# Optimization experiments

Measured on AMD Instinct MI355X. Metric: run time of the kernel, lower is better.

Reference implementation:

```python
"""Hybrid bidirectional encoder trunk: 2 layers with sandwich RMSNorm.

Layer 0 (even): one combined input projection D_MODEL -> 1536 columns split into
  mixer A (chunked gMLP spatial gating, 4 head groups x 128 ch, u/v halves) and
  mixer B (multi-scale centred mean pooling minus identity, 4 channel groups x 128 ch,
  windows 2/4/8/16), outputs concatenated (1024) -> one output projection.
Layer 1 (odd): mixer C, gated short convolution y = W_out(B * conv3(C * h)).
Every layer is followed by a dense SwiGLU FFN. Each sub-layer: x + RMSNorm_post(f(RMSNorm_pre(x))).

Inputs:  x_prompt (BATCH, SEQ, D_MODEL), x_sample (DEC_BATCH, DEC_SEQ, D_MODEL), weights.
Outputs: (y_prompt (BATCH, SEQ, D_MODEL), y_sample (DEC_BATCH, DEC_SEQ, D_MODEL)).
"""
import jax, jax.numpy as jnp
from jax import lax

D_MODEL = 1024
BATCH = 8
SEQ = 4096
DEPTH = 2
DEC_BATCH = 4
DEC_SEQ = 4096

CHUNK = 128
A_HEADS = 4
A_HEAD_DIM = 128
A_WIDTH = A_HEADS * A_HEAD_DIM
B_WINDOWS = (2, 4, 8, 16)
B_GROUPS = len(B_WINDOWS)
B_GROUP_DIM = 128
B_WIDTH = B_GROUPS * B_GROUP_DIM
AB_IN = 2 * A_WIDTH + B_WIDTH
AB_OUT = A_WIDTH + B_WIDTH
C_WIDTH = D_MODEL
CONV_W = 3
D_FF = -(-8 * D_MODEL // (3 * 256)) * 256
N_AB_LAYERS = (DEPTH + 1) // 2
N_C_LAYERS = DEPTH // 2
EPS = 1e-6


def rmsnorm(x, g):
    xf = x.astype(jnp.float32)
    y = xf * lax.rsqrt(jnp.mean(xf * xf, axis=-1, keepdims=True) + EPS)
    return (y * g.astype(jnp.float32)).astype(x.dtype)


def chunk_spatial_gate(u, v, g_v, w_s, b_s):
    bn, s, _ = v.shape
    n_c = s // CHUNK
    vf = v.reshape(bn, n_c, CHUNK, A_HEADS, A_HEAD_DIM).astype(jnp.float32)
    mu = jnp.mean(vf, axis=-1, keepdims=True)
    var = jnp.mean(jnp.square(vf - mu), axis=-1, keepdims=True)
    vn = ((vf - mu) * lax.rsqrt(var + EPS) * g_v.reshape(A_HEADS, A_HEAD_DIM).astype(jnp.float32)).astype(v.dtype)
    mixed = jnp.einsum('hpq,bcqhd->bcphd', w_s, vn) + jnp.transpose(b_s)[:, :, None]
    return u * mixed.reshape(bn, s, A_WIDTH)


def multiscale_pool(z, w_pool, pool_scale):
    s = z.shape[1]
    pos = jnp.arange(s)
    outs = []
    for gi, w in enumerate(B_WINDOWS):
        h = w // 2
        zg = z[..., gi * B_GROUP_DIM:(gi + 1) * B_GROUP_DIM].astype(jnp.float32)
        cs = jnp.cumsum(jnp.pad(zg, ((0, 0), (h + 1, h), (0, 0))), axis=1)
        win_sum = cs[:, w:w + s] - cs[:, 0:s]
        count = (jnp.minimum(pos + h, s) - jnp.maximum(pos - h, 0)).astype(jnp.float32)
        r = (win_sum / count[None, :, None] - zg).astype(z.dtype)
        outs.append(jnp.einsum('bsc,cd->bsd', r, w_pool[gi]))
    return jnp.concatenate(outs, axis=-1) * pool_scale


def mixer_ab(x, w_in, g_v, w_s, b_s, w_pool, pool_scale, w_out):
    hcomb = jnp.einsum('bsd,de->bse', x, w_in)
    u = jax.nn.gelu(hcomb[..., :A_WIDTH])
    v = jax.nn.gelu(hcomb[..., A_WIDTH:2 * A_WIDTH])
    z = hcomb[..., 2 * A_WIDTH:]
    a = chunk_spatial_gate(u, v, g_v, w_s, b_s)
    b = multiscale_pool(z, w_pool, pool_scale)
    return jnp.einsum('bse,ed->bsd', jnp.concatenate([a, b], axis=-1), w_out)


def mixer_c(x, w_in, conv_w, w_out):
    s = x.shape[1]
    hcomb = jnp.einsum('bsd,de->bse', x, w_in)
    gate_b = hcomb[..., :C_WIDTH]
    gate_c = hcomb[..., C_WIDTH:2 * C_WIDTH]
    hv = hcomb[..., 2 * C_WIDTH:]
    t = jnp.pad(gate_c * hv, ((0, 0), (1, 1), (0, 0)))
    conv = t[:, 0:s] * conv_w[0] + t[:, 1:s + 1] * conv_w[1] + t[:, 2:s + 2] * conv_w[2]
    return jnp.einsum('bse,ed->bsd', gate_b * conv, w_out)


def swiglu(x, w_gate, w_up, w_down):
    hg = jnp.einsum('bsd,df->bsf', x, w_gate)
    hu = jnp.einsum('bsd,df->bsf', x, w_up)
    return jnp.einsum('bsf,fd->bsd', jax.nn.silu(hg) * hu, w_down)


def trunk(x, norm_g, ab_w_in, ab_v_norm_g, ab_w_spatial, ab_b_spatial, ab_w_pool,
          ab_pool_scale, ab_w_out, c_w_in, c_conv_w, c_w_out, ffn_w_gate, ffn_w_up, ffn_w_down):
    for layer in range(DEPTH):
        g = norm_g[layer]
        h = rmsnorm(x, g[0])
        i = layer // 2
        if layer % 2 == 0:
            h = mixer_ab(h, ab_w_in[i], ab_v_norm_g[i], ab_w_spatial[i], ab_b_spatial[i],
                         ab_w_pool[i], ab_pool_scale[i], ab_w_out[i])
        else:
            h = mixer_c(h, c_w_in[i], c_conv_w[i], c_w_out[i])
        x = x + rmsnorm(h, g[1])
        h = swiglu(rmsnorm(x, g[2]), ffn_w_gate[layer], ffn_w_up[layer], ffn_w_down[layer])
        x = x + rmsnorm(h, g[3])
    return x


def setup_inputs(seed: int = 0) -> dict:
    key = jax.random.key(seed)
    ks = jax.random.split(key, 17)
    f32 = jnp.float32
    nrm = lambda k, shape, scale: jax.random.normal(k, shape, f32) * scale
    return {
        "x_prompt": jax.random.normal(ks[0], (BATCH, SEQ, D_MODEL), f32),
        "x_sample": jax.random.normal(ks[1], (DEC_BATCH, DEC_SEQ, D_MODEL), f32),
        "norm_g": 1.0 + nrm(ks[2], (DEPTH, 4, D_MODEL), 0.02),
        "ab_w_in": nrm(ks[3], (N_AB_LAYERS, D_MODEL, AB_IN), D_MODEL ** -0.5),
        "ab_v_norm_g": 1.0 + nrm(ks[4], (N_AB_LAYERS, A_WIDTH), 0.02),
        "ab_w_spatial": nrm(ks[5], (N_AB_LAYERS, A_HEADS, CHUNK, CHUNK), CHUNK ** -0.5),
        "ab_b_spatial": 1.0 + nrm(ks[6], (N_AB_LAYERS, A_HEADS, CHUNK), 0.02),
        "ab_w_pool": nrm(ks[7], (N_AB_LAYERS, B_GROUPS, B_GROUP_DIM, B_GROUP_DIM), B_GROUP_DIM ** -0.5),
        "ab_pool_scale": 1.0 + nrm(ks[8], (N_AB_LAYERS, B_WIDTH), 0.02),
        "ab_w_out": nrm(ks[9], (N_AB_LAYERS, AB_OUT, D_MODEL), AB_OUT ** -0.5),
        "c_w_in": nrm(ks[10], (N_C_LAYERS, D_MODEL, 3 * C_WIDTH), D_MODEL ** -0.5),
        "c_conv_w": nrm(ks[11], (N_C_LAYERS, CONV_W, C_WIDTH), CONV_W ** -0.5),
        "c_w_out": nrm(ks[12], (N_C_LAYERS, C_WIDTH, D_MODEL), C_WIDTH ** -0.5),
        "ffn_w_gate": nrm(ks[13], (DEPTH, D_MODEL, D_FF), D_MODEL ** -0.5),
        "ffn_w_up": nrm(ks[14], (DEPTH, D_MODEL, D_FF), D_MODEL ** -0.5),
        "ffn_w_down": nrm(ks[15], (DEPTH, D_FF, D_MODEL), D_FF ** -0.5),
    }


def reference(x_prompt, x_sample, norm_g, ab_w_in, ab_v_norm_g, ab_w_spatial, ab_b_spatial,
              ab_w_pool, ab_pool_scale, ab_w_out, c_w_in, c_conv_w, c_w_out,
              ffn_w_gate, ffn_w_up, ffn_w_down):
    y_prompt = trunk(x_prompt, norm_g, ab_w_in, ab_v_norm_g, ab_w_spatial, ab_b_spatial, ab_w_pool,
                     ab_pool_scale, ab_w_out, c_w_in, c_conv_w, c_w_out, ffn_w_gate, ffn_w_up, ffn_w_down)
    y_sample = trunk(x_sample, norm_g, ab_w_in, ab_v_norm_g, ab_w_spatial, ab_b_spatial, ab_w_pool,
                     ab_pool_scale, ab_w_out, c_w_in, c_conv_w, c_w_out, ffn_w_gate, ffn_w_up, ffn_w_down)
    return (y_prompt, y_sample)
```

## Files before the change

kernel.hip:

```cpp
#include <hip/hip_runtime.h>
#include <hip/hip_cooperative_groups.h>
#include <cstdio>
#include <cstdint>
namespace cg = cooperative_groups;

namespace pg8 {
#define PG8_LAS __attribute__((address_space(3)))
typedef unsigned short bf16_t;
typedef short bf16x8 __attribute__((ext_vector_type(8)));
typedef float f32x4 __attribute__((ext_vector_type(4)));
typedef unsigned u32x4 __attribute__((ext_vector_type(4)));
typedef unsigned u32x2 __attribute__((ext_vector_type(2)));
constexpr int BM = 256, BK = 64, HALF = 128, HTB = HALF * BK * 2  , STAGE_BYTES = 8 * HTB, NXCD = 8, WGM = 8;

__host__ __device__ __forceinline__ int lds_byte(int r, int c) { const int st = (r >> 4) * 2 + (c >> 5), rr = r & 15, cc = c & 31, ob = rr * 64 + cc * 2; return st * 1024 + (ob ^ (((ob >> 9) & 1) << 5)); }
__host__ __device__ __forceinline__ void stage_rc(int b, int& R, int& C) { const int st = b / 1024, sb = b % 1024, swz = sb ^ (((sb >> 9) & 1) << 5); R = (st >> 1) * 16 + swz / 64; C = (st & 1) * 32 + (swz % 64) / 2; }
__host__ __device__ __forceinline__ int perm32(int rho) { const int n = rho >> 4, i = rho & 15; return 8 * (i >> 2) + 4 * n + (i & 3); }

struct Unit { int pm, pn; };
struct Gemm { const bf16_t* A; const bf16_t* Bt; int M, N, K; };

struct StaticOrder {
    int nM, nN, nwg, G, c;
    __host__ __device__ void init(int M, int N, int G_, int c_) { nM = M / BM; nN = N / BM; nwg = nM * nN; G = G_; c = c_; }
    __host__ __device__ bool next(int i, Unit& u) const {
        const long L = (long)i * G + c; if (L >= nwg) return false;
        int wgid = (int)L; { const int q = nwg / NXCD, r = nwg % NXCD, xcd = wgid % NXCD, off = wgid / NXCD; wgid = (xcd < r ? xcd * (q + 1) : r * (q + 1) + (xcd - r) * q) + off; }
        const int nig = WGM * nN, gid = wgid / nig, fm = gid * WGM, gsz = (nM - fm) < WGM ? (nM - fm) : WGM;
        u.pm = fm + ((wgid % nig) % gsz); u.pn = (wgid % nig) / gsz; return true;
    }
    __device__ __forceinline__ void a_ready(const Unit&) const {}
    __device__ __forceinline__ void done(const Unit&) const {}
};

__device__ __forceinline__ unsigned cvt_pk_bf16(float lo, float hi) { unsigned r; asm volatile("v_cvt_pk_bf16_f32 %0, %1, %2" : "=v"(r) : "v"(lo), "v"(hi)); return r; }
__device__ __forceinline__ u32x4 pack8(const f32x4 v0, const f32x4 v1) { u32x4 w; w.x = cvt_pk_bf16(v0[0], v0[1]); w.y = cvt_pk_bf16(v0[2], v0[3]); w.z = cvt_pk_bf16(v1[0], v1[1]); w.w = cvt_pk_bf16(v1[2], v1[3]); return w; }
__device__ __forceinline__ float gelu_tanh(float x) { const float t = x * (1.0f + 0.044715f * x * x) * (-2.302208198f); return x * __builtin_amdgcn_rcpf(1.0f + __builtin_amdgcn_exp2f(t)); }
__device__ __forceinline__ float silu_f(float x) { return x * __builtin_amdgcn_rcpf(1.0f + __builtin_amdgcn_exp2f(x * (-1.4426950409f))); }
__device__ __forceinline__ f32x4 gelu4(const f32x4 v) { return (f32x4){gelu_tanh(v[0]), gelu_tanh(v[1]), gelu_tanh(v[2]), gelu_tanh(v[3])}; }
__device__ __forceinline__ f32x4 silu4(const f32x4 v) { return (f32x4){silu_f(v[0]), silu_f(v[1]), silu_f(v[2]), silu_f(v[3])}; }

struct EpiAct {
    static constexpr bool PERM = true, AFTER_DRAIN = false;
    bf16_t* O; int ldc; int n_act;
    __device__ __forceinline__ void operator()(const f32x4 (&acc)[2][2][4][2], const Unit& u, int wr, int wc, int fr, int fq) const {
        const int row0 = u.pm * BM + wr * 64 + fr, col0 = u.pn * BM + wc * 32 + 8 * fq; const bool act = u.pn < n_act;
#pragma unroll
        for (int ai = 0; ai < 2; ++ai)
#pragma unroll
            for (int m = 0; m < 4; ++m) { bf16_t* rowp = O + (size_t)(row0 + ai * HALF + m * 16) * ldc + col0;
#pragma unroll
                for (int bj = 0; bj < 2; ++bj) { f32x4 v0 = acc[ai][bj][m][0], v1 = acc[ai][bj][m][1];
                    if (act) { v0 = gelu4(v0); v1 = gelu4(v1); }
                    *(u32x4*)(rowp + bj * HALF) = pack8(v0, v1); } }
    }
};
struct EpiStats {
    static constexpr bool PERM = true, AFTER_DRAIN = false;
    bf16_t* O; float* part;
    __device__ __forceinline__ void operator()(const f32x4 (&acc)[2][2][4][2], const Unit& u, int wr, int wc, int fr, int fq) const {
        const int row0 = u.pm * BM + wr * 64 + fr, col0 = u.pn * BM + wc * 32 + 8 * fq;
#pragma unroll
        for (int ai = 0; ai < 2; ++ai)
#pragma unroll
            for (int m = 0; m < 4; ++m) { const int row = row0 + ai * HALF + m * 16; bf16_t* rowp = O + (size_t)row * 1024 + col0; float s = 0.f;
#pragma unroll
                for (int bj = 0; bj < 2; ++bj) { const f32x4 v0 = acc[ai][bj][m][0], v1 = acc[ai][bj][m][1];
                    s += (v0[0] * v0[0] + v0[1] * v0[1]) + (v0[2] * v0[2] + v0[3] * v0[3]) + (v1[0] * v1[0] + v1[1] * v1[1]) + (v1[2] * v1[2] + v1[3] * v1[3]);
                    *(u32x4*)(rowp + bj * HALF) = pack8(v0, v1); }
                s += __shfl_xor(s, 16); s += __shfl_xor(s, 32);
                if (fq == 0) part[(size_t)row * 16 + u.pn * 4 + wc] = s; }
    }
};
struct EpiSwiglu {
    static constexpr bool PERM = true, AFTER_DRAIN = false;
    bf16_t* O; int ldc; bool dry;
    __device__ __forceinline__ void operator()(const f32x4 (&acc)[2][2][4][2], const Unit& u, int wr, int wc, int fr, int fq) const {
        const int row0 = u.pm * BM + wr * 64 + fr, col0 = u.pn * HALF + wc * 32 + 8 * fq;
        if (dry) { if (acc[0][0][0][0][0] == 1.2345e-30f) O[0] = 0; return; }
#pragma unroll
        for (int ai = 0; ai < 2; ++ai)
#pragma unroll
            for (int m = 0; m < 4; ++m) { bf16_t* rowp = O + (size_t)(row0 + ai * HALF + m * 16) * ldc + col0;
                const f32x4 v0 = silu4(acc[ai][0][m][0]) * acc[ai][1][m][0], v1 = silu4(acc[ai][0][m][1]) * acc[ai][1][m][1];
                *(u32x4*)rowp = pack8(v0, v1); }
    }
};
struct EpiMulSplit {
    static constexpr bool PERM = true, AFTER_DRAIN = false;
    bf16_t* T; bf16_t* GB;
    __device__ __forceinline__ void operator()(const f32x4 (&acc)[2][2][4][2], const Unit& u, int wr, int wc, int fr, int fq) const {
        const int row0 = u.pm * BM + wr * 64 + fr;
        if (u.pn < 8) { const int col0 = u.pn * HALF + wc * 32 + 8 * fq;
#pragma unroll
            for (int ai = 0; ai < 2; ++ai)
#pragma unroll
                for (int m = 0; m < 4; ++m) { bf16_t* rowp = T + (size_t)(row0 + ai * HALF + m * 16) * 1024 + col0;
                    *(u32x4*)rowp = pack8(acc[ai][0][m][0] * acc[ai][1][m][0], acc[ai][0][m][1] * acc[ai][1][m][1]); }
        } else { const int col0 = (u.pn - 8) * BM + wc * 32 + 8 * fq;
#pragma unroll
            for (int ai = 0; ai < 2; ++ai)
#pragma unroll
                for (int m = 0; m < 4; ++m) { bf16_t* rowp = GB + (size_t)(row0 + ai * HALF + m * 16) * 1024 + col0;
#pragma unroll
                    for (int bj = 0; bj < 2; ++bj) *(u32x4*)(rowp + bj * HALF) = pack8(acc[ai][bj][m][0], acc[ai][bj][m][1]); }
        }
    }
};

template <class Epi, class Sched, bool ALIGN_EPI = false, bool SP2 = false>
__device__ __forceinline__ void gemm_phase(PG8_LAS unsigned char* lds, const Gemm g, const Sched& S, const Epi& E) {
    const int tid = threadIdx.x, wid = __builtin_amdgcn_readfirstlane(tid >> 6), lane = tid & 63, wr = wid >> 2, wc = wid & 3, fr = lane & 15, fq = lane >> 4;
    const int K = g.K, nt = K / BK;
    unsigned voffA[2], voffB[2];
#pragma unroll
    for (int i = 0; i < 2; ++i) { int R, C; stage_rc(tid * 16 + i * 8192, R, C); const int Rb = Epi::PERM ? ((R & ~31) + perm32(R & 31)) : R;
        voffA[i] = (unsigned)(R * K + C) * 2u; voffB[i] = (unsigned)(Rb * K + C) * 2u; }
    const size_t kstep = (size_t)(BK * 2);
    const size_t hstep = (size_t)HALF * K * 2;
    const size_t tstep = 2 * hstep;
    const unsigned ldsw = (unsigned)wid * 1024u;
    const int aoff = lds_byte(wr * 64 + fr, fq * 8), boff = lds_byte(wc * 32 + fr, fq * 8);
#define PG8_SA(b, h) (((b) * 2 + (h)) * HTB)
#define PG8_SB(b, h) ((4 + (b) * 2 + (h)) * HTB)
#define PG8_STAGE(bufoff, gbase, voff) do { _Pragma("unroll") for (int _i = 0; _i < 2; ++_i) \
        __builtin_amdgcn_global_load_lds((const unsigned*)((const char*)(gbase) + (voff)[_i]), (PG8_LAS unsigned*)(lds + (bufoff) + ldsw + _i * 8192), 16, 0, 0); } while (0)
#define PG8_LDA(dst, b, h) do { _Pragma("unroll") for (int m = 0; m < 4; ++m) _Pragma("unroll") for (int k = 0; k < 2; ++k) dst[m][k] = *(const PG8_LAS bf16x8*)(lds + PG8_SA(b, h) + aoff + m * 2048 + k * 1024); } while (0)
#define PG8_LDB(dst, b, h) do { _Pragma("unroll") for (int n = 0; n < 2; ++n) _Pragma("unroll") for (int k = 0; k < 2; ++k) dst[n][k] = *(const PG8_LAS bf16x8*)(lds + PG8_SB(b, h) + boff + n * 2048 + k * 1024); } while (0)
#define PG8_MMA(ai, bj, At, Bt) do { __builtin_amdgcn_s_setprio(1); _Pragma("unroll") for (int m = 0; m < 4; ++m) _Pragma("unroll") for (int n = 0; n < 2; ++n) _Pragma("unroll") for (int k = 0; k < 2; ++k) \
        acc[ai][bj][m][n] = __builtin_amdgcn_mfma_f32_16x16x32_bf16(Bt[n][k], At[m][k], acc[ai][bj][m][n], 0, 0, 0); __builtin_amdgcn_s_setprio(0); } while (0)
#define PG8_WAIT_V(n) asm volatile("s_waitcnt vmcnt(" #n ")" ::: "memory")
#define PG8_WAIT_L(n) asm volatile("s_waitcnt lgkmcnt(" #n ")" ::: "memory")
#define PG8_BAR __builtin_amdgcn_s_barrier()
#define PG8_SCHED __builtin_amdgcn_sched_barrier(0)
    Unit cur, nxt; int ui = 0;
    if (!S.next(0, cur)) return;
    f32x4 acc[2][2][4][2];
#pragma unroll
    for (int a = 0; a < 2; ++a)
#pragma unroll
        for (int b = 0; b < 2; ++b)
#pragma unroll
            for (int m = 0; m < 4; ++m)
#pragma unroll
                for (int n = 0; n < 2; ++n) acc[a][b][m][n] = (f32x4){0.f, 0.f, 0.f, 0.f};
    bf16x8 At[4][2], B0[2][2], B1[2][2];
    const char* cA = (const char*)g.A + (size_t)cur.pm * tstep; const char* cB = (const char*)g.Bt + (size_t)cur.pn * tstep;
    S.a_ready(cur);
    if constexpr (SP2) {
        PG8_STAGE(PG8_SB(0, 0), cB, voffB); PG8_STAGE(PG8_SB(0, 1), cB + hstep, voffB); PG8_STAGE(PG8_SA(0, 0), cA, voffA); PG8_STAGE(PG8_SA(0, 1), cA + hstep, voffA);
        if (wr == 1) PG8_BAR;
        PG8_WAIT_V(2); PG8_BAR;
        PG8_STAGE(PG8_SB(1, 0), cB + kstep, voffB); PG8_STAGE(PG8_SA(1, 0), cA + kstep, voffA); PG8_STAGE(PG8_SB(1, 1), cB + hstep + kstep, voffB);
        PG8_WAIT_V(6); PG8_BAR;
    } else {
        PG8_STAGE(PG8_SB(0, 0), cB, voffB); PG8_STAGE(PG8_SA(0, 0), cA, voffA); PG8_STAGE(PG8_SB(0, 1), cB + hstep, voffB); PG8_STAGE(PG8_SA(0, 1), cA + hstep, voffA);
        if (wr == 1) PG8_BAR;
        PG8_WAIT_V(4); PG8_BAR;
        PG8_STAGE(PG8_SB(1, 0), cB + kstep, voffB); PG8_STAGE(PG8_SA(1, 0), cA + kstep, voffA); PG8_STAGE(PG8_SB(1, 1), cB + hstep + kstep, voffB);
        PG8_WAIT_V(6); PG8_BAR;
    }
    for (;;) {
        const bool has_next = S.next(ui + 1, nxt);
        const char* nA = has_next ? (const char*)g.A + (size_t)nxt.pm * tstep : cA; const char* nB = has_next ? (const char*)g.Bt + (size_t)nxt.pn * tstep : cB;
        for (int t = 0; t < nt; t += 2) {
            const bool last = (t == nt - 2);
            const char* a1 = cA + (size_t)(t + 1) * kstep;
            const char* a2 = last ? nA : cA + (size_t)(t + 2) * kstep; const char* b2 = last ? nB : cB + (size_t)(t + 2) * kstep;
            const char* a3 = a2 + kstep; const char* b3 = b2 + kstep;
            if (last && has_next) S.a_ready(nxt);
            if constexpr (SP2) {
            PG8_LDB(B0, 0, 0); PG8_LDB(B1, 0, 1); PG8_SCHED; PG8_LDA(At, 0, 0); PG8_STAGE(PG8_SA(1, 1), a1 + hstep, voffA);
            PG8_WAIT_V(8); PG8_WAIT_L(0); PG8_BAR; PG8_MMA(0, 0, At, B0); PG8_MMA(0, 1, At, B1); PG8_BAR; PG8_SCHED;
            PG8_LDA(At, 0, 1); PG8_STAGE(PG8_SB(0, 0), b2, voffB); PG8_STAGE(PG8_SB(0, 1), b2 + hstep, voffB); PG8_STAGE(PG8_SA(0, 0), a2, voffA);
            PG8_WAIT_V(8); PG8_WAIT_L(0); PG8_BAR; PG8_MMA(1, 0, At, B0); PG8_MMA(1, 1, At, B1); PG8_BAR; PG8_SCHED;
            PG8_LDB(B0, 1, 0); PG8_LDB(B1, 1, 1); PG8_SCHED; PG8_LDA(At, 1, 0); PG8_STAGE(PG8_SA(0, 1), a2 + hstep, voffA);
            PG8_WAIT_V(8); PG8_WAIT_L(0); PG8_BAR; PG8_MMA(0, 0, At, B0); PG8_MMA(0, 1, At, B1); PG8_BAR; PG8_SCHED;
            PG8_LDA(At, 1, 1); PG8_STAGE(PG8_SB(1, 0), b3, voffB); PG8_STAGE(PG8_SB(1, 1), b3 + hstep, voffB); PG8_STAGE(PG8_SA(1, 0), a3, voffA);
            PG8_WAIT_V(8); PG8_WAIT_L(0); PG8_BAR; PG8_MMA(1, 0, At, B0); PG8_MMA(1, 1, At, B1); PG8_BAR; PG8_SCHED;
            } else {
            PG8_LDB(B0, 0, 0); PG8_SCHED; PG8_LDA(At, 0, 0); PG8_STAGE(PG8_SA(1, 1), a1 + hstep, voffA);
            PG8_WAIT_L(8); PG8_BAR; PG8_WAIT_L(0); PG8_MMA(0, 0, At, B0); PG8_BAR; PG8_SCHED;
            PG8_LDB(B1, 0, 1); PG8_STAGE(PG8_SB(0, 0), b2, voffB);
            PG8_BAR; PG8_WAIT_L(0); PG8_MMA(0, 1, At, B1); PG8_BAR;
            PG8_LDA(At, 0, 1); PG8_STAGE(PG8_SA(0, 0), a2, voffA);
            PG8_BAR; PG8_WAIT_L(0); PG8_MMA(1, 0, At, B0); PG8_BAR; PG8_SCHED;
            PG8_STAGE(PG8_SB(0, 1), b2 + hstep, voffB);
            PG8_WAIT_V(6); PG8_BAR; PG8_MMA(1, 1, At, B1); PG8_BAR;
            PG8_LDB(B0, 1, 0); PG8_SCHED; PG8_LDA(At, 1, 0); PG8_STAGE(PG8_SA(0, 1), a2 + hstep, voffA);
            PG8_WAIT_L(8); PG8_BAR; PG8_WAIT_L(0); PG8_MMA(0, 0, At, B0); PG8_BAR; PG8_SCHED;
            PG8_LDB(B1, 1, 1); PG8_STAGE(PG8_SB(1, 0), b3, voffB);
            PG8_BAR; PG8_WAIT_L(0); PG8_MMA(0, 1, At, B1); PG8_BAR;
            PG8_LDA(At, 1, 1); PG8_STAGE(PG8_SA(1, 0), a3, voffA);
            PG8_BAR; PG8_WAIT_L(0); PG8_MMA(1, 0, At, B0); PG8_BAR; PG8_SCHED;
            PG8_STAGE(PG8_SB(1, 1), b3 + hstep, voffB);
            PG8_WAIT_V(6); PG8_BAR; PG8_MMA(1, 1, At, B1); PG8_BAR;
            }
        }
        if constexpr (ALIGN_EPI) { if (wr == 0) PG8_BAR; }
        if constexpr (!Epi::AFTER_DRAIN) { E(acc, cur, wr, wc, fr, fq); S.done(cur); }
        if (!has_next) break;
#pragma unroll
        for (int a = 0; a < 2; ++a)
#pragma unroll
            for (int b = 0; b < 2; ++b)
#pragma unroll
                for (int m = 0; m < 4; ++m)
#pragma unroll
                    for (int n = 0; n < 2; ++n) acc[a][b][m][n] = (f32x4){0.f, 0.f, 0.f, 0.f};
        cur = nxt; cA = nA; cB = nB; ++ui;
        if constexpr (ALIGN_EPI) { if (wr == 1) PG8_BAR; }
    }
    PG8_WAIT_V(0);
    if constexpr (!ALIGN_EPI) { if (wr == 0) PG8_BAR; }
    PG8_BAR;
#undef PG8_SA
#undef PG8_SB
#undef PG8_STAGE
#undef PG8_LDA
#undef PG8_LDB
#undef PG8_MMA
#undef PG8_WAIT_V
#undef PG8_WAIT_L
#undef PG8_BAR
#undef PG8_SCHED
}
}

constexpr int D = 1024, SEQ = 4096, MP = 8 * SEQ, MS = 4 * SEQ, M = MP + MS;
constexpr int AB_IN = 1536, FF = 2816, CIN = 3072;
constexpr float EPS = 1e-6f;
constexpr int NWAVES = 8, NTHR = 512;

constexpr size_t MiB = 1u << 20;
constexpr size_t WS_WSB = 1 * MiB, WS_WPT = 1 * MiB + 128 * 1024;
constexpr size_t WS_W1 = 2 * MiB, WS_WO0 = 5 * MiB, WS_WGU0 = 7 * MiB, WS_WD0 = 18 * MiB, WS_WCI = 24 * MiB, WS_WCO = 30 * MiB, WS_WGU1 = 32 * MiB, WS_WD1 = 43 * MiB;
constexpr size_t WS_RINV = 48 * MiB + 512 * 1024;
constexpr size_t WS_PART = 49 * MiB;
constexpr size_t WS_HF = 52 * MiB;
constexpr size_t WS_HC = WS_HF, WS_T = WS_HF, WS_GB = WS_HF + 96 * MiB;
constexpr size_t WS_HN = 316 * MiB;
constexpr size_t WS_MB = 412 * MiB;
constexpr size_t WS_END = 508 * MiB;
static_assert(WS_WD1 + (size_t)D * FF * 2 <= WS_RINV && WS_RINV + (size_t)M * 4 <= WS_PART && WS_PART + (size_t)M * 64 <= WS_HF && WS_HF + (size_t)M * FF * 2 <= WS_HN && WS_HN + (size_t)M * D * 2 <= WS_MB && WS_MB + (size_t)M * D * 2 <= WS_END, "d_ws map");
static_assert(WS_HC + (size_t)M * AB_IN * 2 <= WS_HN && WS_GB + (size_t)M * D * 2 <= WS_HN, "overlay map");

constexpr int LDS_BYTES = 147456;

#define LAS __attribute__((address_space(3)))
typedef unsigned short bf16;
typedef float f32x4 __attribute__((ext_vector_type(4)));
typedef unsigned u32x4 __attribute__((ext_vector_type(4)));
typedef unsigned u32x2 __attribute__((ext_vector_type(2)));
typedef short bf16x8 __attribute__((ext_vector_type(8)));
#define LDS_WAIT() asm volatile("s_waitcnt lgkmcnt(0)" ::: "memory")
__device__ __forceinline__ unsigned f2bf(float f) { unsigned u = __builtin_bit_cast(unsigned, f); return (u + 0x7fffu + ((u >> 16) & 1u)) >> 16; }
__device__ __forceinline__ unsigned pk2(float lo, float hi) { return f2bf(lo) | (f2bf(hi) << 16); }
__device__ __forceinline__ float bflo(unsigned u) { return __uint_as_float(u << 16); }
__device__ __forceinline__ float bfhi(unsigned u) { return __uint_as_float(u & 0xffff0000u); }
__device__ __forceinline__ float wave_sum(float v) {
#pragma unroll
    for (int o = 1; o < 64; o <<= 1) v += __shfl_xor(v, o);
    return v;
}


#define XB_TMO      128
#define XB_XCNT(j)  (256  + 64 * (j))
#define XB_XSUB(j)  (1280 + 64 * (j))
#define XB_XGEN(j)  (2304 + 64 * (j))
#define XB_TOP      3328
#define XB_TOPGEN   3392
#define XCD_BAR_WORDS 3456
#define XB_SPIN_CAP (1u << 18)
__device__ __forceinline__ unsigned xb_ld(unsigned* p)              { return __hip_atomic_load(p, __ATOMIC_RELAXED, __HIP_MEMORY_SCOPE_AGENT); }
__device__ __forceinline__ unsigned xb_add(unsigned* p, unsigned v) { return __hip_atomic_fetch_add(p, v, __ATOMIC_RELAXED, __HIP_MEMORY_SCOPE_AGENT); }
__device__ __forceinline__ unsigned xb_xcc_id() { return (unsigned)__builtin_amdgcn_s_getreg((3 << 11) | 20) & 0xFu; }
#define XB_SPIN(cond, bar) do { unsigned _sp = 0; while (cond) { __builtin_amdgcn_s_sleep(1); \
    if ((++_sp & 255u) == 0u) { if (xb_ld(&(bar)[XB_TMO])) break; if (_sp > XB_SPIN_CAP) { atomicAdd(&(bar)[XB_TMO], 1u); break; } } } } while (0)
struct XcdBarrier { unsigned* bar; unsigned x; volatile LAS unsigned* st; };
__device__ __forceinline__ XcdBarrier xcd_barrier_post(unsigned* bar, volatile LAS unsigned* st) {
    XcdBarrier b; b.bar = bar; b.x = xb_xcc_id(); b.st = st;
    if (threadIdx.x == 0) (void)xb_add(&bar[XB_XCNT(b.x)], 1u);
    return b;
}
__device__ __forceinline__ void xcd_barrier_complete(unsigned* bar, unsigned x, unsigned& nloc, unsigned& nx) {
    const unsigned G = gridDim.x * gridDim.y * gridDim.z;
    unsigned sum, cnt, mine, sp = 0u;
    for (;;) {
        sum = 0u; cnt = 0u; mine = 0u;
#pragma unroll
        for (unsigned j = 0; j < 16; ++j) { const unsigned c = xb_ld(&bar[XB_XCNT(j)]); sum += c; cnt += (c > 0u) ? 1u : 0u; mine = (j == x) ? c : mine; }
        if (sum == G) break;
        __builtin_amdgcn_s_sleep(1);
        if ((++sp & 255u) == 0u) { if (xb_ld(&bar[XB_TMO])) break; if (sp > XB_SPIN_CAP) { atomicAdd(&bar[XB_TMO], 1u); break; } }
    }
    nloc = mine > 0u ? mine : 1u; nx = cnt > 0u ? cnt : 1u;
}
__device__ __forceinline__ void xcd_barrier(const XcdBarrier& b) {
    asm volatile("s_waitcnt vmcnt(0)" ::: "memory");
    __syncthreads();
    if (threadIdx.x == 0) {
        unsigned* bar = b.bar;
        __builtin_amdgcn_s_waitcnt(0);
        unsigned nloc = b.st[0], nx = b.st[1];
        if (nloc == 0u) { xcd_barrier_complete(bar, b.x, nloc, nx); b.st[0] = nloc; b.st[1] = nx; }
        const unsigned old = xb_add(&bar[XB_XSUB(b.x)], 1u);
        const unsigned gen = old / nloc;
        if (old + 1u == (gen + 1u) * nloc) {
            __builtin_amdgcn_fence(__ATOMIC_RELEASE, "agent");
            asm volatile("s_waitcnt vmcnt(0)" ::: "memory");
            const unsigned og = xb_add(&bar[XB_TOP], 1u);
            const unsigned tg = og / nx;
            if (og + 1u == (tg + 1u) * nx) xb_add(&bar[XB_TOPGEN], 1u);
            else XB_SPIN(xb_ld(&bar[XB_TOPGEN]) == tg, bar);
            __builtin_amdgcn_fence(__ATOMIC_ACQUIRE, "agent");
            xb_add(&bar[XB_XGEN(b.x)], 1u);
            asm volatile("s_waitcnt vmcnt(0)" ::: "memory");
        } else {
            XB_SPIN(xb_ld(&bar[XB_XGEN(b.x)]) == gen, bar);
            __builtin_amdgcn_fence(__ATOMIC_ACQUIRE, "agent");
            asm volatile("s_waitcnt vmcnt(0)" ::: "memory");
        }
    }
    __syncthreads();
}

struct Frame {
    LAS unsigned char* lds;
    int tid, lane, wave, G;
    const float* in[16]; float* out; unsigned char* ws;
};

__device__ __forceinline__ int map_row(int mode, int n0) {
    if (mode == 0) return n0;
    if (mode == 1) return 256 * (n0 >> 7) + (n0 & 127);
    if (mode == 2) return 256 * (n0 >> 7) + 128 + (n0 & 127);
    if (n0 < 1024) return 2048 + n0;
    if (n0 < 2048) { const int j = n0 - 1024; return 256 * (j >> 7) + (j & 127); }
    { const int j = n0 - 2048; return 256 * (j >> 7) + 128 + (j & 127); }
}
__device__ __forceinline__ void p0_transpose_item(const float* W, int K, int N, bf16* WT, int mode, LAS float* scr, int item, int lane) {
    const int nblk = N / 32, kb = item / nblk, nb = item % nblk, k0 = 64 * kb, n0 = 32 * nb; const int drow0 = map_row(mode, n0);
#pragma unroll 8
    for (int i = 0; i < 32; ++i) { const int kk = 2 * i + (lane >> 5); scr[kk * 33 + (lane & 31)] = W[(size_t)(k0 + kk) * N + n0 + (lane & 31)]; }
    LDS_WAIT(); asm volatile("" ::: "memory");
    const int c = lane & 7;
#pragma unroll
    for (int j = 0; j < 4; ++j) { const int n = (lane >> 3) + 8 * j; const LAS float* s = scr + (8 * c) * 33 + n;
        u32x4 o; o.x = pk2(s[0 * 33], s[1 * 33]); o.y = pk2(s[2 * 33], s[3 * 33]); o.z = pk2(s[4 * 33], s[5 * 33]); o.w = pk2(s[6 * 33], s[7 * 33]);
        *(u32x4*)(WT + (size_t)(drow0 + n) * K + k0 + 8 * c) = o; }
    LDS_WAIT(); asm volatile("" ::: "memory");
}

template <int MODE>
__device__ __forceinline__ void norm_phase(const Frame& F, const float* gold, const float* gpost, const float* gpre) {
    const int lane = F.lane, c0 = 8 * lane; const int gw = blockIdx.x * NWAVES + F.wave, NGW = F.G * NWAVES;
    const bf16* MBp = (const bf16*)(F.ws + WS_MB); const float* part = (const float*)(F.ws + WS_PART); bf16* HN = (bf16*)(F.ws + WS_HN); float* RINV = (float*)(F.ws + WS_RINV);
    f32x4 gp[4], gn[4], go[4];
#pragma unroll
    for (int j = 0; j < 4; ++j) { const int c = c0 + (j >> 1) * 512 + (j & 1) * 4;
        gp[j] = (MODE != 0) ? *(const f32x4*)(gpost + c) : (f32x4){0.f, 0.f, 0.f, 0.f};
        gn[j] = (MODE != 3) ? *(const f32x4*)(gpre + c) : (f32x4){0.f, 0.f, 0.f, 0.f};
        if (MODE >= 2) { const f32x4 t = *(const f32x4*)(gold + c); go[j] = (f32x4){1.0f / t[0], 1.0f / t[1], 1.0f / t[2], 1.0f / t[3]}; } else go[j] = (f32x4){0.f, 0.f, 0.f, 0.f}; }
    for (int row = gw; row < M; row += NGW) {
        f32x4 x[4];
        if (MODE <= 1) {
            const float* xr = row < MP ? F.in[0] + (size_t)row * D : F.in[1] + (size_t)(row - MP) * D;
#pragma unroll
            for (int j = 0; j < 4; ++j) x[j] = *(const f32x4*)(xr + c0 + (j >> 1) * 512 + (j & 1) * 4);
        } else {
            const bf16* hr = HN + (size_t)row * D; const float ri = RINV[row];
            const u32x4 h0 = *(const u32x4*)(hr + c0), h1 = *(const u32x4*)(hr + 512 + c0);
            x[0] = (f32x4){bflo(h0.x), bfhi(h0.x), bflo(h0.y), bfhi(h0.y)} * ri * go[0];
            x[1] = (f32x4){bflo(h0.z), bfhi(h0.z), bflo(h0.w), bfhi(h0.w)} * ri * go[1];
            x[2] = (f32x4){bflo(h1.x), bfhi(h1.x), bflo(h1.y), bfhi(h1.y)} * ri * go[2];
            x[3] = (f32x4){bflo(h1.z), bfhi(h1.z), bflo(h1.w), bfhi(h1.w)} * ri * go[3];
        }
        if (MODE != 0) {
            const bf16* mr = MBp + (size_t)row * D;
            const u32x4 m0 = *(const u32x4*)(mr + c0), m1 = *(const u32x4*)(mr + 512 + c0);
            const float ps = lane < 16 ? part[(size_t)row * 16 + lane] : 0.f;
            const float rstd = 1.0f / sqrtf(wave_sum(ps) * (1.0f / D) + EPS);
            x[0] += (f32x4){bflo(m0.x), bfhi(m0.x), bflo(m0.y), bfhi(m0.y)} * rstd * gp[0];
            x[1] += (f32x4){bflo(m0.z), bfhi(m0.z), bflo(m0.w), bfhi(m0.w)} * rstd * gp[1];
            x[2] += (f32x4){bflo(m1.x), bfhi(m1.x), bflo(m1.y), bfhi(m1.y)} * rstd * gp[2];
            x[3] += (f32x4){bflo(m1.z), bfhi(m1.z), bflo(m1.w), bfhi(m1.w)} * rstd * gp[3];
        }
        if (MODE == 3) {
            float* orow = F.out + (size_t)row * D;
#pragma unroll
            for (int j = 0; j < 4; ++j) *(f32x4*)(orow + c0 + (j >> 1) * 512 + (j & 1) * 4) = x[j];
        } else {
            float s2 = 0.f;
#pragma unroll
            for (int j = 0; j < 4; ++j) s2 += (x[j][0] * x[j][0] + x[j][1] * x[j][1]) + (x[j][2] * x[j][2] + x[j][3] * x[j][3]);
            const float rinv = sqrtf(wave_sum(s2) * (1.0f / D) + EPS), r2 = 1.0f / rinv;
            if (MODE != 0 && lane == 0) RINV[row] = rinv;
            bf16* hr = HN + (size_t)row * D;
#pragma unroll
            for (int h = 0; h < 2; ++h) { const f32x4 a = x[2 * h] * r2 * gn[2 * h], b = x[2 * h + 1] * r2 * gn[2 * h + 1];
                u32x4 o; o.x = pk2(a[0], a[1]); o.y = pk2(a[2], a[3]); o.z = pk2(b[0], b[1]); o.w = pk2(b[2], b[3]);
                *(u32x4*)(hr + c0 + h * 512) = o; }
        }
    }
}

__device__ __forceinline__ void p0_prologue(const Frame& F) {
    LAS float* scr = (LAS float*)(F.lds + F.wave * 16384);
    const int gw = blockIdx.x * NWAVES + F.wave, NGW = F.G * NWAVES;
    constexpr int I_W1 = 16 * 48, I_SQ = 16 * 32, I_GU = 16 * 88, I_DN = 44 * 32, I_CI = 16 * 96;
    constexpr int NITEMS = I_W1 + I_SQ + 2 * (2 * I_GU + I_DN) + I_CI + I_SQ;
    for (int it = gw; it < NITEMS; it += NGW) {
        int r = it; const float* W; int K, N, mode; size_t off;
        if (r < I_W1) { W = F.in[3]; K = D; N = AB_IN; mode = 0; off = WS_W1; }
        else if ((r -= I_W1) < I_SQ) { W = F.in[9]; K = D; N = D; mode = 0; off = WS_WO0; }
        else if ((r -= I_SQ) < I_GU) { W = F.in[13]; K = D; N = FF; mode = 1; off = WS_WGU0; }
        else if ((r -= I_GU) < I_GU) { W = F.in[14]; K = D; N = FF; mode = 2; off = WS_WGU0; }
        else if ((r -= I_GU) < I_DN) { W = F.in[15]; K = FF; N = D; mode = 0; off = WS_WD0; }
        else if ((r -= I_DN) < I_CI) { W = F.in[10]; K = D; N = CIN; mode = 3; off = WS_WCI; }
        else if ((r -= I_CI) < I_SQ) { W = F.in[12]; K = D; N = D; mode = 0; off = WS_WCO; }
        else if ((r -= I_SQ) < I_GU) { W = F.in[13] + (size_t)D * FF; K = D; N = FF; mode = 1; off = WS_WGU1; }
        else if ((r -= I_GU) < I_GU) { W = F.in[14] + (size_t)D * FF; K = D; N = FF; mode = 2; off = WS_WGU1; }
        else { r -= I_GU; W = F.in[15] + (size_t)D * FF; K = FF; N = D; mode = 0; off = WS_WD1; }
        p0_transpose_item(W, K, N, (bf16*)(F.ws + off), mode, scr, r, F.lane);
    }
    bf16* WSB = (bf16*)(F.ws + WS_WSB); bf16* WPT = (bf16*)(F.ws + WS_WPT);
    for (int i = blockIdx.x * NTHR + F.tid; i < 65536; i += F.G * NTHR) {
        WSB[i] = (bf16)f2bf(F.in[5][i]);
        const int g = i >> 14, d = (i >> 7) & 127, c = i & 127;
        WPT[i] = (bf16)f2bf(F.in[7][(g * 128 + c) * 128 + d]);
    }
    norm_phase<0>(F, nullptr, nullptr, F.in[2]);
}

constexpr int MXS = 272;
__device__ __forceinline__ void mm128(const LAS unsigned char* X, const LAS unsigned char* Y, int w, int fr, int fq, f32x4 (&acc)[8]) {
#pragma unroll
    for (int db = 0; db < 8; ++db) acc[db] = (f32x4){0.f, 0.f, 0.f, 0.f};
#pragma unroll
    for (int ks = 0; ks < 4; ++ks) {
        const bf16x8 yb = *(const LAS bf16x8*)(Y + (16 * w + fr) * MXS + ks * 64 + fq * 16);
#pragma unroll
        for (int db = 0; db < 8; ++db) { const bf16x8 xa = *(const LAS bf16x8*)(X + (db * 16 + fr) * MXS + ks * 64 + fq * 16);
            acc[db] = __builtin_amdgcn_mfma_f32_16x16x32_bf16(xa, yb, acc[db], 0, 0, 0); }
    }
}
__device__ __forceinline__ void mixer_phase(const Frame& F) {
    LAS unsigned char* X = F.lds; LAS unsigned char* Y = F.lds + 128 * MXS; LAS unsigned char* Z = F.lds + 256 * MXS;
    const int tid = F.tid, lane = F.lane, w = F.wave, fr = lane & 15, fq = lane >> 4;
    const bf16* HC = (const bf16*)(F.ws + WS_HC); bf16* AB = (bf16*)(F.ws + WS_HN);
    const bf16* WSB = (const bf16*)(F.ws + WS_WSB); const bf16* WPT = (const bf16*)(F.ws + WS_WPT);
    const float* gv = F.in[4]; const float* bs = F.in[6]; const float* psc = F.in[8];
    for (int idx = blockIdx.x; idx < (M / 128) * 8; idx += F.G) {
        const int chunk = idx >> 3, sub = idx & 7, r0 = chunk * 128;
        if (sub < 4) {
            const int h = sub;
#pragma unroll
            for (int i = 0; i < 4; ++i) { const int pc = tid + i * NTHR, row = pc >> 4, c16 = pc & 15;
                *(LAS u32x4*)(Y + row * MXS + c16 * 16) = *(const u32x4*)(WSB + (h * 128 + row) * 128 + c16 * 8); }
            { const int row = tid >> 2, seg = tid & 3; const bf16* vp = HC + (size_t)(r0 + row) * AB_IN + 512 + h * 128 + seg * 32;
              float v[32];
#pragma unroll
              for (int i = 0; i < 4; ++i) { const u32x4 rw = *(const u32x4*)(vp + 8 * i);
                  v[8 * i + 0] = bflo(rw.x); v[8 * i + 1] = bfhi(rw.x); v[8 * i + 2] = bflo(rw.y); v[8 * i + 3] = bfhi(rw.y);
                  v[8 * i + 4] = bflo(rw.z); v[8 * i + 5] = bfhi(rw.z); v[8 * i + 6] = bflo(rw.w); v[8 * i + 7] = bfhi(rw.w); }
              float s = 0.f;
#pragma unroll
              for (int e = 0; e < 32; ++e) s += v[e];
              s += __shfl_xor(s, 1); s += __shfl_xor(s, 2); const float mu = s * (1.0f / 128.0f);
              float q = 0.f;
#pragma unroll
              for (int e = 0; e < 32; ++e) { v[e] -= mu; q += v[e] * v[e]; }
              q += __shfl_xor(q, 1); q += __shfl_xor(q, 2); const float rstd = 1.0f / sqrtf(q * (1.0f / 128.0f) + EPS);
              const float* gvp = gv + h * 128 + seg * 32;
#pragma unroll
              for (int e4 = 0; e4 < 8; ++e4) { const f32x4 g4 = *(const f32x4*)(gvp + 4 * e4);
#pragma unroll
                  for (int e = 0; e < 4; ++e) { const int d = seg * 32 + 4 * e4 + e;
                      *(LAS unsigned short*)(X + d * MXS + row * 2) = (unsigned short)f2bf(v[4 * e4 + e] * rstd * g4[e]); } }
            }
            __syncthreads();
            f32x4 acc[8]; mm128(X, Y, w, fr, fq, acc);
            const int p = 16 * w + fr; const float bias = bs[h * 128 + p];
            const bf16* up = HC + (size_t)(r0 + p) * AB_IN + h * 128 + fq * 4; bf16* op = AB + (size_t)(r0 + p) * D + h * 128 + fq * 4;
#pragma unroll
            for (int db = 0; db < 8; ++db) { const u32x2 uu = *(const u32x2*)(up + db * 16);
                u32x2 o; o.x = pk2(bflo(uu.x) * (acc[db][0] + bias), bfhi(uu.x) * (acc[db][1] + bias)); o.y = pk2(bflo(uu.y) * (acc[db][2] + bias), bfhi(uu.y) * (acc[db][3] + bias));
                *(u32x2*)(op + db * 16) = o; }
            __syncthreads();
        } else {
            const int gi = sub - 4, hh = 1 << gi; const int pos0 = r0 & (SEQ - 1);
#pragma unroll
            for (int i = 0; i < 4; ++i) { const int pc = tid + i * NTHR, row = pc >> 4, c16 = pc & 15;
                *(LAS u32x4*)(X + row * MXS + c16 * 16) = *(const u32x4*)(WPT + (gi * 128 + row) * 128 + c16 * 8); }
            for (int pc = tid; pc < 144 * 16; pc += NTHR) { const int zr = pc >> 4, c16 = pc & 15, pos = pos0 + zr - 8;
                u32x4 val = (u32x4){0u, 0u, 0u, 0u};
                if (pos >= 0 && pos < SEQ) val = *(const u32x4*)(HC + (size_t)(r0 + zr - 8) * AB_IN + 1024 + gi * 128 + c16 * 8);
                *(LAS u32x4*)(Z + zr * MXS + c16 * 16) = val; }
            __syncthreads();
            { const int i = tid >> 2, seg = tid & 3, pos = pos0 + i;
              const int hi = (pos + hh < SEQ) ? pos + hh : SEQ, lo = (pos - hh > 0) ? pos - hh : 0; const float inv = 1.0f / (float)(hi - lo);
#pragma unroll
              for (int gq = 0; gq < 4; ++gq) { const int cb = (seg * 32 + gq * 8) * 2;
                  float s[8];
#pragma unroll
                  for (int e = 0; e < 8; ++e) s[e] = 0.f;
                  for (int j = -hh; j < hh; ++j) { const u32x4 rw = *(const LAS u32x4*)(Z + (i + 8 + j) * MXS + cb);
                      s[0] += bflo(rw.x); s[1] += bfhi(rw.x); s[2] += bflo(rw.y); s[3] += bfhi(rw.y); s[4] += bflo(rw.z); s[5] += bfhi(rw.z); s[6] += bflo(rw.w); s[7] += bfhi(rw.w); }
                  const u32x4 zc = *(const LAS u32x4*)(Z + (i + 8) * MXS + cb);
                  u32x4 o; o.x = pk2(s[0] * inv - bflo(zc.x), s[1] * inv - bfhi(zc.x)); o.y = pk2(s[2] * inv - bflo(zc.y), s[3] * inv - bfhi(zc.y));
                  o.z = pk2(s[4] * inv - bflo(zc.z), s[5] * inv - bfhi(zc.z)); o.w = pk2(s[6] * inv - bflo(zc.w), s[7] * inv - bfhi(zc.w));
                  *(LAS u32x4*)(Y + i * MXS + cb) = o; }
            }
            __syncthreads();
            f32x4 acc[8]; mm128(X, Y, w, fr, fq, acc);
            const int i = 16 * w + fr; const float* pp = psc + gi * 128 + fq * 4; bf16* op = AB + (size_t)(r0 + i) * D + 512 + gi * 128 + fq * 4;
#pragma unroll
            for (int db = 0; db < 8; ++db) { const f32x4 sc = *(const f32x4*)(pp + db * 16); const f32x4 r = acc[db] * sc;
                u32x2 o; o.x = pk2(r[0], r[1]); o.y = pk2(r[2], r[3]); *(u32x2*)(op + db * 16) = o; }
            __syncthreads();
        }
    }
}

__device__ __forceinline__ void conv_phase(const Frame& F) {
    const bf16* T = (const bf16*)(F.ws + WS_T); const bf16* GB = (const bf16*)(F.ws + WS_GB); bf16* CV = (bf16*)(F.ws + WS_GB);
    const float* cw = F.in[11];
    for (int item = blockIdx.x * NTHR + F.tid; item < M * 128; item += F.G * NTHR) {
        const int row = item >> 7, c8 = (item & 127) * 8, pos = row & (SEQ - 1);
        const size_t o = (size_t)row * D + c8;
        const u32x4 z4 = (u32x4){0u, 0u, 0u, 0u};
        const u32x4 t1 = *(const u32x4*)(T + o), t0 = pos > 0 ? *(const u32x4*)(T + o - D) : z4, t2 = pos < SEQ - 1 ? *(const u32x4*)(T + o + D) : z4, gb = *(const u32x4*)(GB + o);
        const f32x4 w0a = *(const f32x4*)(cw + c8), w0b = *(const f32x4*)(cw + c8 + 4), w1a = *(const f32x4*)(cw + D + c8), w1b = *(const f32x4*)(cw + D + c8 + 4),
                    w2a = *(const f32x4*)(cw + 2 * D + c8), w2b = *(const f32x4*)(cw + 2 * D + c8 + 4);
        const f32x4 a0 = (f32x4){bflo(t0.x), bfhi(t0.x), bflo(t0.y), bfhi(t0.y)}, b0 = (f32x4){bflo(t0.z), bfhi(t0.z), bflo(t0.w), bfhi(t0.w)};
        const f32x4 a1 = (f32x4){bflo(t1.x), bfhi(t1.x), bflo(t1.y), bfhi(t1.y)}, b1 = (f32x4){bflo(t1.z), bfhi(t1.z), bflo(t1.w), bfhi(t1.w)};
        const f32x4 a2 = (f32x4){bflo(t2.x), bfhi(t2.x), bflo(t2.y), bfhi(t2.y)}, b2 = (f32x4){bflo(t2.z), bfhi(t2.z), bflo(t2.w), bfhi(t2.w)};
        const f32x4 ga = (f32x4){bflo(gb.x), bfhi(gb.x), bflo(gb.y), bfhi(gb.y)}, gbb = (f32x4){bflo(gb.z), bfhi(gb.z), bflo(gb.w), bfhi(gb.w)};
        const f32x4 ra = ga * (a0 * w0a + a1 * w1a + a2 * w2a), rb = gbb * (b0 * w0b + b1 * w1b + b2 * w2b);
        u32x4 ov; ov.x = pk2(ra[0], ra[1]); ov.y = pk2(ra[2], ra[3]); ov.z = pk2(rb[0], rb[1]); ov.w = pk2(rb[2], rb[3]);
        *(u32x4*)(CV + o) = ov;
    }
}

struct Args { const float* in[16]; float* out; unsigned char* ws; };
__global__ void __launch_bounds__(NTHR, 2) mk_fwd(Args args) {
    extern __shared__ __attribute__((aligned(16))) unsigned char lds_raw[];
    cg::grid_group grid = cg::this_grid();
    Frame F;
    F.lds = (LAS unsigned char*)lds_raw;
    F.tid = threadIdx.x; F.lane = F.tid & 63; F.wave = __builtin_amdgcn_readfirstlane(F.tid >> 6); F.G = gridDim.x;
#pragma unroll
    for (int i = 0; i < 16; ++i) F.in[i] = args.in[i];
    F.out = args.out; F.ws = args.ws;
    unsigned char* ws = args.ws;
    bf16* HN = (bf16*)(ws + WS_HN); bf16* MB = (bf16*)(ws + WS_MB); bf16* HF = (bf16*)(ws + WS_HF); float* PART = (float*)(ws + WS_PART);
    const float* ng = F.in[2];
    const int bid = (int)blockIdx.x;

    volatile LAS unsigned* bst = (volatile LAS unsigned*)(F.lds + LDS_BYTES - 64);
    if (F.tid < 16) bst[F.tid] = 0u;
    unsigned* barw = (unsigned*)ws;
    if (bid == 0) for (int i = F.tid; i < XCD_BAR_WORDS; i += NTHR) __hip_atomic_store(barw + i, 0u, __ATOMIC_RELAXED, __HIP_MEMORY_SCOPE_AGENT);
    p0_prologue(F);
    grid.sync();
    const XcdBarrier xbar = xcd_barrier_post(barw, bst);
#define GRID_BAR() xcd_barrier(xbar)
    { pg8::Gemm g{HN, (const bf16*)(ws + WS_W1), M, AB_IN, D}; pg8::StaticOrder S; S.init(M, AB_IN, F.G, bid);
      pg8::EpiAct E{(bf16*)(ws + WS_HC), AB_IN, 4};
      pg8::gemm_phase<pg8::EpiAct, pg8::StaticOrder, true, true>(F.lds, g, S, E); }
    GRID_BAR();
    mixer_phase(F);
    GRID_BAR();
    { pg8::Gemm g{HN, (const bf16*)(ws + WS_WO0), M, D, D}; pg8::StaticOrder S; S.init(M, D, F.G, bid);
      pg8::EpiStats E{MB, PART};
      pg8::gemm_phase<pg8::EpiStats, pg8::StaticOrder, true, true>(F.lds, g, S, E); }
    GRID_BAR();
    norm_phase<1>(F, nullptr, ng + 1 * D, ng + 2 * D);
    GRID_BAR();
    { pg8::Gemm g{HN, (const bf16*)(ws + WS_WGU0), M, 2 * FF, D}; pg8::StaticOrder S; S.init(M, 2 * FF, F.G, bid);
      pg8::EpiSwiglu E{HF, FF, false};
      pg8::gemm_phase<pg8::EpiSwiglu, pg8::StaticOrder, true, true>(F.lds, g, S, E); }
    GRID_BAR();
#ifdef PROBE_P5
    { pg8::Gemm g{HN, (const bf16*)(ws + WS_WGU0), M, 2 * FF, D}; pg8::StaticOrder S; S.init(M, 2 * FF, F.G, bid);
      pg8::EpiSwiglu E{HF, FF, (PROBE_P5 == 2) && (args.out != nullptr)};
      pg8::gemm_phase<pg8::EpiSwiglu, pg8::StaticOrder, true, true>(F.lds, g, S, E); }
    GRID_BAR();
#endif
    { pg8::Gemm g{HF, (const bf16*)(ws + WS_WD0), M, D, FF}; pg8::StaticOrder S; S.init(M, D, F.G, bid);
      pg8::EpiStats E{MB, PART};
      pg8::gemm_phase<pg8::EpiStats, pg8::StaticOrder, true, true>(F.lds, g, S, E); }
    GRID_BAR();
    norm_phase<2>(F, ng + 2 * D, ng + 3 * D, ng + 4 * D);
    GRID_BAR();
    { pg8::Gemm g{HN, (const bf16*)(ws + WS_WCI), M, CIN, D}; pg8::StaticOrder S; S.init(M, CIN, F.G, bid);
      pg8::EpiMulSplit E{(bf16*)(ws + WS_T), (bf16*)(ws + WS_GB)};
      pg8::gemm_phase<pg8::EpiMulSplit, pg8::StaticOrder, true, true>(F.lds, g, S, E); }
    GRID_BAR();
    conv_phase(F);
    GRID_BAR();
    { pg8::Gemm g{(const bf16*)(ws + WS_GB), (const bf16*)(ws + WS_WCO), M, D, D}; pg8::StaticOrder S; S.init(M, D, F.G, bid);
      pg8::EpiStats E{MB, PART};
      pg8::gemm_phase<pg8::EpiStats, pg8::StaticOrder, true, true>(F.lds, g, S, E); }
    GRID_BAR();
    norm_phase<2>(F, ng + 4 * D, ng + 5 * D, ng + 6 * D);
    GRID_BAR();
    { pg8::Gemm g{HN, (const bf16*)(ws + WS_WGU1), M, 2 * FF, D}; pg8::StaticOrder S; S.init(M, 2 * FF, F.G, bid);
      pg8::EpiSwiglu E{HF, FF, false};
      pg8::gemm_phase<pg8::EpiSwiglu, pg8::StaticOrder, true, true>(F.lds, g, S, E); }
    GRID_BAR();
    { pg8::Gemm g{HF, (const bf16*)(ws + WS_WD1), M, D, FF}; pg8::StaticOrder S; S.init(M, D, F.G, bid);
      pg8::EpiStats E{MB, PART};
      pg8::gemm_phase<pg8::EpiStats, pg8::StaticOrder, true, true>(F.lds, g, S, E); }
    GRID_BAR();
    norm_phase<3>(F, ng + 6 * D, ng + 7 * D, nullptr);
}

extern "C" void kernel_launch(void* const* d_in, const int* in_sizes, int n_in, void* d_out, int out_size, void* d_ws, size_t ws_size, hipStream_t stream) {
    static int grid = 0;
    if (grid == 0) {
        if (n_in != 16 || out_size != M * D || ws_size < WS_END) { fprintf(stderr, "kernel_launch: unexpected shapes (n_in %d, out %d, ws %zu); nothing launched\n", n_in, out_size, ws_size); grid = -1; return; }
        int dev = 0, cus = 0, per_cu = 0;
        if (hipGetDevice(&dev) != hipSuccess || hipDeviceGetAttribute(&cus, hipDeviceAttributeMultiprocessorCount, dev) != hipSuccess) { grid = -1; return; }
        if (hipFuncSetAttribute((const void*)mk_fwd, hipFuncAttributeMaxDynamicSharedMemorySize, LDS_BYTES) != hipSuccess) { fprintf(stderr, "kernel_launch: hipFuncSetAttribute failed\n"); grid = -1; return; }
        if (hipOccupancyMaxActiveBlocksPerMultiprocessor(&per_cu, (const void*)mk_fwd, NTHR, LDS_BYTES) != hipSuccess || per_cu < 1) { fprintf(stderr, "kernel_launch: occupancy query says %d\n", per_cu); per_cu = 1; }
        (void)hipGetLastError();
        grid = cus;
    }
    if (grid < 0) return;
    Args a{};
    for (int i = 0; i < 16; ++i) a.in[i] = (const float*)d_in[i];
    a.out = (float*)d_out; a.ws = (unsigned char*)d_ws;
    void* kargs[] = {&a};
    hipError_t e = hipLaunchCooperativeKernel((const void*)mk_fwd, dim3(grid), dim3(NTHR), kargs, LDS_BYTES, stream);
    if (e != hipSuccess) fprintf(stderr, "kernel_launch: cooperative launch failed: %s (grid %d)\n", hipGetErrorString(e), grid);
}
```

Measured before the change: 2.508 ms.

## Overlap weight conversion with GEMM tails and batch norm/conv/mixer phases

Splits the one-shot weight transpose prologue into three sets, and runs the later sets on blocks left idle by the tail wave of preceding GEMMs. Norm and conv phases process four rows per wave or thread to batch loads. The mixer gets double-buffered LDS, a prefetch of the next tile, a swizzled layout, and fewer barriers. bf16 packing moves to the hardware cvt instruction, and the mixer output gets its own buffer so the first norm can read it without a copy. The barrier reset moves to a host memset, the initial grid.sync is dropped, the grid is rounded to a multiple of 8, and a probe path is removed. This adds complexity and risks correctness in the reworked barrier initialisation and buffer overlays.

```diff
diff --git a/kernel.hip b/kernel.hip
--- a/kernel.hip
+++ b/kernel.hip
@@ -74,10 +74,9 @@
 };
 struct EpiSwiglu {
     static constexpr bool PERM = true, AFTER_DRAIN = false;
-    bf16_t* O; int ldc; bool dry;
+    bf16_t* O; int ldc;
     __device__ __forceinline__ void operator()(const f32x4 (&acc)[2][2][4][2], const Unit& u, int wr, int wc, int fr, int fq) const {
         const int row0 = u.pm * BM + wr * 64 + fr, col0 = u.pn * HALF + wc * 32 + 8 * fq;
-        if (dry) { if (acc[0][0][0][0][0] == 1.2345e-30f) O[0] = 0; return; }
 #pragma unroll
         for (int ai = 0; ai < 2; ++ai)
 #pragma unroll
@@ -238,12 +237,12 @@
 constexpr size_t WS_RINV = 48 * MiB + 512 * 1024;
 constexpr size_t WS_PART = 49 * MiB;
 constexpr size_t WS_HF = 52 * MiB;
-constexpr size_t WS_HC = WS_HF, WS_T = WS_HF, WS_GB = WS_HF + 96 * MiB;
+constexpr size_t WS_HC = WS_HF, WS_T = WS_HF, WS_GB = WS_HF + 96 * MiB, WS_AB = WS_HF + 144 * MiB;
 constexpr size_t WS_HN = 316 * MiB;
 constexpr size_t WS_MB = 412 * MiB;
 constexpr size_t WS_END = 508 * MiB;
 static_assert(WS_WD1 + (size_t)D * FF * 2 <= WS_RINV && WS_RINV + (size_t)M * 4 <= WS_PART && WS_PART + (size_t)M * 64 <= WS_HF && WS_HF + (size_t)M * FF * 2 <= WS_HN && WS_HN + (size_t)M * D * 2 <= WS_MB && WS_MB + (size_t)M * D * 2 <= WS_END, "d_ws map");
-static_assert(WS_HC + (size_t)M * AB_IN * 2 <= WS_HN && WS_GB + (size_t)M * D * 2 <= WS_HN, "overlay map");
+static_assert(WS_HC + (size_t)M * AB_IN * 2 <= WS_AB && WS_AB + (size_t)M * D * 2 <= WS_HN && WS_GB + (size_t)M * D * 2 <= WS_HN, "overlay map");
 
 constexpr int LDS_BYTES = 147456;
 
@@ -255,7 +254,7 @@
 typedef short bf16x8 __attribute__((ext_vector_type(8)));
 #define LDS_WAIT() asm volatile("s_waitcnt lgkmcnt(0)" ::: "memory")
 __device__ __forceinline__ unsigned f2bf(float f) { unsigned u = __builtin_bit_cast(unsigned, f); return (u + 0x7fffu + ((u >> 16) & 1u)) >> 16; }
-__device__ __forceinline__ unsigned pk2(float lo, float hi) { return f2bf(lo) | (f2bf(hi) << 16); }
+__device__ __forceinline__ unsigned pk2(float lo, float hi) { unsigned r; asm("v_cvt_pk_bf16_f32 %0, %1, %2" : "=v"(r) : "v"(lo), "v"(hi)); return r; }
 __device__ __forceinline__ float bflo(unsigned u) { return __uint_as_float(u << 16); }
 __device__ __forceinline__ float bfhi(unsigned u) { return __uint_as_float(u & 0xffff0000u); }
 __device__ __forceinline__ float wave_sum(float v) {
@@ -355,6 +354,7 @@
 
 template <int MODE>
 __device__ __forceinline__ void norm_phase(const Frame& F, const float* gold, const float* gpost, const float* gpre) {
+    constexpr int R = 4;
     const int lane = F.lane, c0 = 8 * lane; const int gw = blockIdx.x * NWAVES + F.wave, NGW = F.G * NWAVES;
     const bf16* MBp = (const bf16*)(F.ws + WS_MB); const float* part = (const float*)(F.ws + WS_PART); bf16* HN = (bf16*)(F.ws + WS_HN); float* RINV = (float*)(F.ws + WS_RINV);
     f32x4 gp[4], gn[4], go[4];
@@ -363,78 +363,88 @@
         gp[j] = (MODE != 0) ? *(const f32x4*)(gpost + c) : (f32x4){0.f, 0.f, 0.f, 0.f};
         gn[j] = (MODE != 3) ? *(const f32x4*)(gpre + c) : (f32x4){0.f, 0.f, 0.f, 0.f};
         if (MODE >= 2) { const f32x4 t = *(const f32x4*)(gold + c); go[j] = (f32x4){1.0f / t[0], 1.0f / t[1], 1.0f / t[2], 1.0f / t[3]}; } else go[j] = (f32x4){0.f, 0.f, 0.f, 0.f}; }
-    for (int row = gw; row < M; row += NGW) {
-        f32x4 x[4];
-        if (MODE <= 1) {
-            const float* xr = row < MP ? F.in[0] + (size_t)row * D : F.in[1] + (size_t)(row - MP) * D;
-#pragma unroll
-            for (int j = 0; j < 4; ++j) x[j] = *(const f32x4*)(xr + c0 + (j >> 1) * 512 + (j & 1) * 4);
+    for (int base = gw * R; base < M; base += NGW * R) {
+        f32x4 xf[R][4]; u32x4 hr0[R], hr1[R], mr0[R], mr1[R]; float ps[R], ri[R];
+#pragma unroll
+        for (int r = 0; r < R; ++r) { const int row = base + r;
+            if (MODE <= 1) { const float* xr = row < MP ? F.in[0] + (size_t)row * D : F.in[1] + (size_t)(row - MP) * D;
+#pragma unroll
+                for (int j = 0; j < 4; ++j) xf[r][j] = *(const f32x4*)(xr + c0 + (j >> 1) * 512 + (j & 1) * 4);
+            } else { const bf16* hr = HN + (size_t)row * D; hr0[r] = *(const u32x4*)(hr + c0); hr1[r] = *(const u32x4*)(hr + 512 + c0); ri[r] = RINV[row]; }
+            if (MODE != 0) { const bf16* mr = MBp + (size_t)row * D; mr0[r] = *(const u32x4*)(mr + c0); mr1[r] = *(const u32x4*)(mr + 512 + c0);
+                ps[r] = lane < 16 ? part[(size_t)row * 16 + lane] : 0.f; } }
+#pragma unroll
+        for (int r = 0; r < R; ++r) { const int row = base + r;
+            f32x4 x[4];
+            if (MODE <= 1) {
+#pragma unroll
+                for (int j = 0; j < 4; ++j) x[j] = xf[r][j];
+            } else { const u32x4 h0 = hr0[r], h1 = hr1[r]; const float rr = ri[r];
+                x[0] = (f32x4){bflo(h0.x), bfhi(h0.x), bflo(h0.y), bfhi(h0.y)} * rr * go[0];
+                x[1] = (f32x4){bflo(h0.z), bfhi(h0.z), bflo(h0.w), bfhi(h0.w)} * rr * go[1];
+                x[2] = (f32x4){bflo(h1.x), bfhi(h1.x), bflo(h1.y), bfhi(h1.y)} * rr * go[2];
+                x[3] = (f32x4){bflo(h1.z), bfhi(h1.z), bflo(h1.w), bfhi(h1.w)} * rr * go[3]; }
+            if (MODE != 0) { const u32x4 m0 = mr0[r], m1 = mr1[r];
+                const float rstd = 1.0f / sqrtf(wave_sum(ps[r]) * (1.0f / D) + EPS);
+                x[0] += (f32x4){bflo(m0.x), bfhi(m0.x), bflo(m0.y), bfhi(m0.y)} * rstd * gp[0];
+                x[1] += (f32x4){bflo(m0.z), bfhi(m0.z), bflo(m0.w), bfhi(m0.w)} * rstd * gp[1];
+                x[2] += (f32x4){bflo(m1.x), bfhi(m1.x), bflo(m1.y), bfhi(m1.y)} * rstd * gp[2];
+                x[3] += (f32x4){bflo(m1.z), bfhi(m1.z), bflo(m1.w), bfhi(m1.w)} * rstd * gp[3]; }
+            if (MODE == 3) { float* orow = F.out + (size_t)row * D;
+#pragma unroll
+                for (int j = 0; j < 4; ++j) *(f32x4*)(orow + c0 + (j >> 1) * 512 + (j & 1) * 4) = x[j];
+            } else {
+                float s2 = 0.f;
+#pragma unroll
+                for (int j = 0; j < 4; ++j) s2 += (x[j][0] * x[j][0] + x[j][1] * x[j][1]) + (x[j][2] * x[j][2] + x[j][3] * x[j][3]);
+                const float rinv = sqrtf(wave_sum(s2) * (1.0f / D) + EPS), r2 = 1.0f / rinv;
+                if (lane == 0) RINV[row] = rinv;
+                bf16* ho = HN + (size_t)row * D;
+#pragma unroll
+                for (int h = 0; h < 2; ++h) { const f32x4 a = x[2 * h] * r2 * gn[2 * h], b = x[2 * h + 1] * r2 * gn[2 * h + 1];
+                    u32x4 o; o.x = pk2(a[0], a[1]); o.y = pk2(a[2], a[3]); o.z = pk2(b[0], b[1]); o.w = pk2(b[2], b[3]);
+                    *(u32x4*)(ho + c0 + h * 512) = o; }
+            }
+        }
+    }
+}
+
+__device__ __forceinline__ void convert_weights(const Frame& F, int set, int gw, int NGW) {
+    LAS float* scr = (LAS float*)(F.lds + F.wave * 16384);
+    constexpr int I_W1 = 16 * 48, I_SQ = 16 * 32, I_GU = 16 * 88, I_DN = 44 * 32, I_CI = 16 * 96;
+    const int nitems = set == 0 ? I_W1 + I_SQ : set == 1 ? 2 * I_GU + I_DN : I_CI + I_SQ + 2 * I_GU + I_DN;
+    for (int it = gw; it < nitems; it += NGW) {
+        int r = it; const float* W; int K, N, mode; size_t off;
+        if (set == 0) {
+            if (r < I_W1) { W = F.in[3]; K = D; N = AB_IN; mode = 0; off = WS_W1; }
+            else { r -= I_W1; W = F.in[9]; K = D; N = D; mode = 0; off = WS_WO0; }
+        } else if (set == 1) {
+            if (r < I_GU) { W = F.in[13]; K = D; N = FF; mode = 1; off = WS_WGU0; }
+            else if ((r -= I_GU) < I_GU) { W = F.in[14]; K = D; N = FF; mode = 2; off = WS_WGU0; }
+            else { r -= I_GU; W = F.in[15]; K = FF; N = D; mode = 0; off = WS_WD0; }
         } else {
-            const bf16* hr = HN + (size_t)row * D; const float ri = RINV[row];
-            const u32x4 h0 = *(const u32x4*)(hr + c0), h1 = *(const u32x4*)(hr + 512 + c0);
-            x[0] = (f32x4){bflo(h0.x), bfhi(h0.x), bflo(h0.y), bfhi(h0.y)} * ri * go[0];
-            x[1] = (f32x4){bflo(h0.z), bfhi(h0.z), bflo(h0.w), bfhi(h0.w)} * ri * go[1];
-            x[2] = (f32x4){bflo(h1.x), bfhi(h1.x), bflo(h1.y), bfhi(h1.y)} * ri * go[2];
-            x[3] = (f32x4){bflo(h1.z), bfhi(h1.z), bflo(h1.w), bfhi(h1.w)} * ri * go[3];
+            if (r < I_CI) { W = F.in[10]; K = D; N = CIN; mode = 3; off = WS_WCI; }
+            else if ((r -= I_CI) < I_SQ) { W = F.in[12]; K = D; N = D; mode = 0; off = WS_WCO; }
+            else if ((r -= I_SQ) < I_GU) { W = F.in[13] + (size_t)D * FF; K = D; N = FF; mode = 1; off = WS_WGU1; }
+            else if ((r -= I_GU) < I_GU) { W = F.in[14] + (size_t)D * FF; K = D; N = FF; mode = 2; off = WS_WGU1; }
+            else { r -= I_GU; W = F.in[15] + (size_t)D * FF; K = FF; N = D; mode = 0; off = WS_WD1; }
         }
-        if (MODE != 0) {
-            const bf16* mr = MBp + (size_t)row * D;
-            const u32x4 m0 = *(const u32x4*)(mr + c0), m1 = *(const u32x4*)(mr + 512 + c0);
-            const float ps = lane < 16 ? part[(size_t)row * 16 + lane] : 0.f;
-            const float rstd = 1.0f / sqrtf(wave_sum(ps) * (1.0f / D) + EPS);
-            x[0] += (f32x4){bflo(m0.x), bfhi(m0.x), bflo(m0.y), bfhi(m0.y)} * rstd * gp[0];
-            x[1] += (f32x4){bflo(m0.z), bfhi(m0.z), bflo(m0.w), bfhi(m0.w)} * rstd * gp[1];
-            x[2] += (f32x4){bflo(m1.x), bfhi(m1.x), bflo(m1.y), bfhi(m1.y)} * rstd * gp[2];
-            x[3] += (f32x4){bflo(m1.z), bfhi(m1.z), bflo(m1.w), bfhi(m1.w)} * rstd * gp[3];
-        }
-        if (MODE == 3) {
-            float* orow = F.out + (size_t)row * D;
-#pragma unroll
-            for (int j = 0; j < 4; ++j) *(f32x4*)(orow + c0 + (j >> 1) * 512 + (j & 1) * 4) = x[j];
-        } else {
-            float s2 = 0.f;
-#pragma unroll
-            for (int j = 0; j < 4; ++j) s2 += (x[j][0] * x[j][0] + x[j][1] * x[j][1]) + (x[j][2] * x[j][2] + x[j][3] * x[j][3]);
-            const float rinv = sqrtf(wave_sum(s2) * (1.0f / D) + EPS), r2 = 1.0f / rinv;
-            if (MODE != 0 && lane == 0) RINV[row] = rinv;
-            bf16* hr = HN + (size_t)row * D;
-#pragma unroll
-            for (int h = 0; h < 2; ++h) { const f32x4 a = x[2 * h] * r2 * gn[2 * h], b = x[2 * h + 1] * r2 * gn[2 * h + 1];
-                u32x4 o; o.x = pk2(a[0], a[1]); o.y = pk2(a[2], a[3]); o.z = pk2(b[0], b[1]); o.w = pk2(b[2], b[3]);
-                *(u32x4*)(hr + c0 + h * 512) = o; }
-        }
-    }
-}
-
+        p0_transpose_item(W, K, N, (bf16*)(F.ws + off), mode, scr, r, F.lane);
+    }
+}
 __device__ __forceinline__ void p0_prologue(const Frame& F) {
-    LAS float* scr = (LAS float*)(F.lds + F.wave * 16384);
-    const int gw = blockIdx.x * NWAVES + F.wave, NGW = F.G * NWAVES;
-    constexpr int I_W1 = 16 * 48, I_SQ = 16 * 32, I_GU = 16 * 88, I_DN = 44 * 32, I_CI = 16 * 96;
-    constexpr int NITEMS = I_W1 + I_SQ + 2 * (2 * I_GU + I_DN) + I_CI + I_SQ;
-    for (int it = gw; it < NITEMS; it += NGW) {
-        int r = it; const float* W; int K, N, mode; size_t off;
-        if (r < I_W1) { W = F.in[3]; K = D; N = AB_IN; mode = 0; off = WS_W1; }
-        else if ((r -= I_W1) < I_SQ) { W = F.in[9]; K = D; N = D; mode = 0; off = WS_WO0; }
-        else if ((r -= I_SQ) < I_GU) { W = F.in[13]; K = D; N = FF; mode = 1; off = WS_WGU0; }
-        else if ((r -= I_GU) < I_GU) { W = F.in[14]; K = D; N = FF; mode = 2; off = WS_WGU0; }
-        else if ((r -= I_GU) < I_DN) { W = F.in[15]; K = FF; N = D; mode = 0; off = WS_WD0; }
-        else if ((r -= I_DN) < I_CI) { W = F.in[10]; K = D; N = CIN; mode = 3; off = WS_WCI; }
-        else if ((r -= I_CI) < I_SQ) { W = F.in[12]; K = D; N = D; mode = 0; off = WS_WCO; }
-        else if ((r -= I_SQ) < I_GU) { W = F.in[13] + (size_t)D * FF; K = D; N = FF; mode = 1; off = WS_WGU1; }
-        else if ((r -= I_GU) < I_GU) { W = F.in[14] + (size_t)D * FF; K = D; N = FF; mode = 2; off = WS_WGU1; }
-        else { r -= I_GU; W = F.in[15] + (size_t)D * FF; K = FF; N = D; mode = 0; off = WS_WD1; }
-        p0_transpose_item(W, K, N, (bf16*)(F.ws + off), mode, scr, r, F.lane);
-    }
+    convert_weights(F, 0, blockIdx.x * NWAVES + F.wave, F.G * NWAVES);
     bf16* WSB = (bf16*)(F.ws + WS_WSB); bf16* WPT = (bf16*)(F.ws + WS_WPT);
     for (int i = blockIdx.x * NTHR + F.tid; i < 65536; i += F.G * NTHR) {
-        WSB[i] = (bf16)f2bf(F.in[5][i]);
+        WSB[i] = (bf16)pk2(F.in[5][i], 0.f);
         const int g = i >> 14, d = (i >> 7) & 127, c = i & 127;
-        WPT[i] = (bf16)f2bf(F.in[7][(g * 128 + c) * 128 + d]);
+        WPT[i] = (bf16)pk2(F.in[7][(g * 128 + c) * 128 + d], 0.f);
     }
     norm_phase<0>(F, nullptr, nullptr, F.in[2]);
 }
 
 constexpr int MXS = 272;
+template <bool XSWZ>
 __device__ __forceinline__ void mm128(const LAS unsigned char* X, const LAS unsigned char* Y, int w, int fr, int fq, f32x4 (&acc)[8]) {
 #pragma unroll
     for (int db = 0; db < 8; ++db) acc[db] = (f32x4){0.f, 0.f, 0.f, 0.f};
@@ -442,29 +452,43 @@
     for (int ks = 0; ks < 4; ++ks) {
         const bf16x8 yb = *(const LAS bf16x8*)(Y + (16 * w + fr) * MXS + ks * 64 + fq * 16);
 #pragma unroll
-        for (int db = 0; db < 8; ++db) { const bf16x8 xa = *(const LAS bf16x8*)(X + (db * 16 + fr) * MXS + ks * 64 + fq * 16);
+        for (int db = 0; db < 8; ++db) { const bf16x8 xa = *(const LAS bf16x8*)(X + (db * 16 + fr) * MXS + ((ks * 64 + fq * 16) ^ (XSWZ ? (db >> 1) * 32 : 0)));
             acc[db] = __builtin_amdgcn_mfma_f32_16x16x32_bf16(xa, yb, acc[db], 0, 0, 0); }
     }
 }
 __device__ __forceinline__ void mixer_phase(const Frame& F) {
-    LAS unsigned char* X = F.lds; LAS unsigned char* Y = F.lds + 128 * MXS; LAS unsigned char* Z = F.lds + 256 * MXS;
+    LAS unsigned char* Wl = F.lds; LAS unsigned char* B0 = F.lds + 128 * MXS; LAS unsigned char* B1 = F.lds + 256 * MXS;
     const int tid = F.tid, lane = F.lane, w = F.wave, fr = lane & 15, fq = lane >> 4;
-    const bf16* HC = (const bf16*)(F.ws + WS_HC); bf16* AB = (bf16*)(F.ws + WS_HN);
+    const bf16* HC = (const bf16*)(F.ws + WS_HC); bf16* AB = (bf16*)(F.ws + WS_AB);
     const bf16* WSB = (const bf16*)(F.ws + WS_WSB); const bf16* WPT = (const bf16*)(F.ws + WS_WPT);
     const float* gv = F.in[4]; const float* bs = F.in[6]; const float* psc = F.in[8];
-    for (int idx = blockIdx.x; idx < (M / 128) * 8; idx += F.G) {
-        const int chunk = idx >> 3, sub = idx & 7, r0 = chunk * 128;
-        if (sub < 4) {
-            const int h = sub;
-#pragma unroll
-            for (int i = 0; i < 4; ++i) { const int pc = tid + i * NTHR, row = pc >> 4, c16 = pc & 15;
-                *(LAS u32x4*)(Y + row * MXS + c16 * 16) = *(const u32x4*)(WSB + (h * 128 + row) * 128 + c16 * 8); }
-            { const int row = tid >> 2, seg = tid & 3; const bf16* vp = HC + (size_t)(r0 + row) * AB_IN + 512 + h * 128 + seg * 32;
-              float v[32];
-#pragma unroll
-              for (int i = 0; i < 4; ++i) { const u32x4 rw = *(const u32x4*)(vp + 8 * i);
+    constexpr int NU = (M / 128) * 8;
+    const bool fixed = (F.G & 7) == 0;
+    int cur_sub = -1;
+    const int idx0 = blockIdx.x;
+    if (idx0 >= NU) return;
+    if ((idx0 & 7) < 4) {
+        const int row = tid >> 2, seg = tid & 3;
+        u32x4 raw[4];
+        { const int chunk = idx0 >> 3, h = idx0 & 7; const bf16* vp = HC + (size_t)(chunk * 128 + row) * AB_IN + 512 + h * 128 + seg * 32;
+#pragma unroll
+          for (int i = 0; i < 4; ++i) raw[i] = *(const u32x4*)(vp + 8 * i); }
+        int it = 0;
+        for (int idx = idx0; idx < NU; idx += F.G, ++it) {
+            const int chunk = idx >> 3, h = idx & 7, r0 = chunk * 128;
+            LAS unsigned char* X = (it & 1) ? B1 : B0;
+            if (h != cur_sub) { if (cur_sub >= 0) __syncthreads(); cur_sub = h;
+#pragma unroll
+                for (int i = 0; i < 4; ++i) { const int pc = tid + i * NTHR, rw = pc >> 4, c16 = pc & 15;
+                    *(LAS u32x4*)(Wl + rw * MXS + c16 * 16) = *(const u32x4*)(WSB + (h * 128 + rw) * 128 + c16 * 8); } }
+            { float v[32];
+#pragma unroll
+              for (int i = 0; i < 4; ++i) { const u32x4 rw = raw[i];
                   v[8 * i + 0] = bflo(rw.x); v[8 * i + 1] = bfhi(rw.x); v[8 * i + 2] = bflo(rw.y); v[8 * i + 3] = bfhi(rw.y);
                   v[8 * i + 4] = bflo(rw.z); v[8 * i + 5] = bfhi(rw.z); v[8 * i + 6] = bflo(rw.w); v[8 * i + 7] = bfhi(rw.w); }
+              { const int nidx = idx + F.G; if (nidx < NU) { const bf16* vp = HC + (size_t)((nidx >> 3) * 128 + row) * AB_IN + 512 + (nidx & 7) * 128 + seg * 32;
+#pragma unroll
+                  for (int i = 0; i < 4; ++i) raw[i] = *(const u32x4*)(vp + 8 * i); } }
               float s = 0.f;
 #pragma unroll
               for (int e = 0; e < 32; ++e) s += v[e];
@@ -477,70 +501,98 @@
 #pragma unroll
               for (int e4 = 0; e4 < 8; ++e4) { const f32x4 g4 = *(const f32x4*)(gvp + 4 * e4);
 #pragma unroll
-                  for (int e = 0; e < 4; ++e) { const int d = seg * 32 + 4 * e4 + e;
-                      *(LAS unsigned short*)(X + d * MXS + row * 2) = (unsigned short)f2bf(v[4 * e4 + e] * rstd * g4[e]); } }
+                  for (int e = 0; e < 4; e += 2) { const int d = seg * 32 + 4 * e4 + e; const unsigned pw = pk2(v[4 * e4 + e] * rstd * g4[e], v[4 * e4 + e + 1] * rstd * g4[e + 1]);
+                      *(LAS unsigned short*)(X + d * MXS + ((row * 2) ^ (seg * 32))) = (unsigned short)pw;
+                      *(LAS unsigned short*)(X + (d + 1) * MXS + ((row * 2) ^ (seg * 32))) = (unsigned short)(pw >> 16); } }
+            }
+            const int p = 16 * w + fr; const float bias = bs[h * 128 + p];
+            const bf16* up = HC + (size_t)(r0 + p) * AB_IN + h * 128 + fq * 4; bf16* op = AB + (size_t)(r0 + p) * D + h * 128 + fq * 4;
+            u32x2 uu[8];
+#pragma unroll
+            for (int db = 0; db < 8; ++db) uu[db] = *(const u32x2*)(up + db * 16);
+            __syncthreads();
+            f32x4 acc[8]; mm128<true>(X, Wl, w, fr, fq, acc);
+#pragma unroll
+            for (int db = 0; db < 8; ++db) {
+                u32x2 o; o.x = pk2(bflo(uu[db].x) * (acc[db][0] + bias), bfhi(uu[db].x) * (acc[db][1] + bias)); o.y = pk2(bflo(uu[db].y) * (acc[db][2] + bias), bfhi(uu[db].y) * (acc[db][3] + bias));
+                *(u32x2*)(op + db * 16) = o; }
+            if (!fixed) __syncthreads();
+        }
+    } else {
+        u32x4 raw[5];
+        auto zload = [&](int idx) {
+            const int chunk = idx >> 3, gi = (idx & 7) - 4, r0 = chunk * 128, pos0 = r0 & (SEQ - 1);
+#pragma unroll
+            for (int k = 0; k < 5; ++k) { const int pc = tid + k * NTHR; raw[k] = (u32x4){0u, 0u, 0u, 0u};
+                if (pc < 144 * 16) { const int zr = pc >> 4, c16 = pc & 15, pos = pos0 + zr - 8;
+                    if (pos >= 0 && pos < SEQ) raw[k] = *(const u32x4*)(HC + (size_t)(r0 + zr - 8) * AB_IN + 1024 + gi * 128 + c16 * 8); } }
+        };
+        zload(idx0);
+        for (int idx = idx0; idx < NU; idx += F.G) {
+            const int chunk = idx >> 3, gi = (idx & 7) - 4, r0 = chunk * 128, hh = 1 << gi, pos0 = r0 & (SEQ - 1);
+            if (gi != cur_sub) { cur_sub = gi;
+#pragma unroll
+                for (int i = 0; i < 4; ++i) { const int pc = tid + i * NTHR, rw = pc >> 4, c16 = pc & 15;
+                    *(LAS u32x4*)(Wl + rw * MXS + c16 * 16) = *(const u32x4*)(WPT + (gi * 128 + rw) * 128 + c16 * 8); } }
+#pragma unroll
+            for (int k = 0; k < 5; ++k) { const int pc = tid + k * NTHR; if (pc < 144 * 16) *(LAS u32x4*)(B1 + (pc >> 4) * MXS + (pc & 15) * 16) = raw[k]; }
+            __syncthreads();
+            { const int nidx = idx + F.G; if (nidx < NU) zload(nidx); }
+            {
+              const int cgb = (tid & 15) * 16, i0 = (tid >> 4) * 4;
+              float s[8];
+#pragma unroll
+              for (int e = 0; e < 8; ++e) s[e] = 0.f;
+              for (int j = -hh; j < hh; ++j) { const u32x4 rw = *(const LAS u32x4*)(B1 + (i0 + 8 + j) * MXS + cgb);
+                  s[0] += bflo(rw.x); s[1] += bfhi(rw.x); s[2] += bflo(rw.y); s[3] += bfhi(rw.y); s[4] += bflo(rw.z); s[5] += bfhi(rw.z); s[6] += bflo(rw.w); s[7] += bfhi(rw.w); }
+#pragma unroll
+              for (int k = 0; k < 4; ++k) { const int i = i0 + k, pos = pos0 + i;
+                  if (k > 0) { const u32x4 ra = *(const LAS u32x4*)(B1 + (i + 7 + hh) * MXS + cgb), rs = *(const LAS u32x4*)(B1 + (i + 7 - hh) * MXS + cgb);
+                      s[0] += bflo(ra.x) - bflo(rs.x); s[1] += bfhi(ra.x) - bfhi(rs.x); s[2] += bflo(ra.y) - bflo(rs.y); s[3] += bfhi(ra.y) - bfhi(rs.y);
+                      s[4] += bflo(ra.z) - bflo(rs.z); s[5] += bfhi(ra.z) - bfhi(rs.z); s[6] += bflo(ra.w) - bflo(rs.w); s[7] += bfhi(ra.w) - bfhi(rs.w); }
+                  const int hi = (pos + hh < SEQ) ? pos + hh : SEQ, lo = (pos - hh > 0) ? pos - hh : 0; const float inv = 1.0f / (float)(hi - lo);
+                  const u32x4 zc = *(const LAS u32x4*)(B1 + (i + 8) * MXS + cgb);
+                  u32x4 o; o.x = pk2(s[0] * inv - bflo(zc.x), s[1] * inv - bfhi(zc.x)); o.y = pk2(s[2] * inv - bflo(zc.y), s[3] * inv - bfhi(zc.y));
+                  o.z = pk2(s[4] * inv - bflo(zc.z), s[5] * inv - bfhi(zc.z)); o.w = pk2(s[6] * inv - bflo(zc.w), s[7] * inv - bfhi(zc.w));
+                  *(LAS u32x4*)(B0 + i * MXS + cgb) = o; }
             }
             __syncthreads();
-            f32x4 acc[8]; mm128(X, Y, w, fr, fq, acc);
-            const int p = 16 * w + fr; const float bias = bs[h * 128 + p];
-            const bf16* up = HC + (size_t)(r0 + p) * AB_IN + h * 128 + fq * 4; bf16* op = AB + (size_t)(r0 + p) * D + h * 128 + fq * 4;
-#pragma unroll
-            for (int db = 0; db < 8; ++db) { const u32x2 uu = *(const u32x2*)(up + db * 16);
-                u32x2 o; o.x = pk2(bflo(uu.x) * (acc[db][0] + bias), bfhi(uu.x) * (acc[db][1] + bias)); o.y = pk2(bflo(uu.y) * (acc[db][2] + bias), bfhi(uu.y) * (acc[db][3] + bias));
-                *(u32x2*)(op + db * 16) = o; }
-            __syncthreads();
-        } else {
-            const int gi = sub - 4, hh = 1 << gi; const int pos0 = r0 & (SEQ - 1);
-#pragma unroll
-            for (int i = 0; i < 4; ++i) { const int pc = tid + i * NTHR, row = pc >> 4, c16 = pc & 15;
-                *(LAS u32x4*)(X + row * MXS + c16 * 16) = *(const u32x4*)(WPT + (gi * 128 + row) * 128 + c16 * 8); }
-            for (int pc = tid; pc < 144 * 16; pc += NTHR) { const int zr = pc >> 4, c16 = pc & 15, pos = pos0 + zr - 8;
-                u32x4 val = (u32x4){0u, 0u, 0u, 0u};
-                if (pos >= 0 && pos < SEQ) val = *(const u32x4*)(HC + (size_t)(r0 + zr - 8) * AB_IN + 1024 + gi * 128 + c16 * 8);
-                *(LAS u32x4*)(Z + zr * MXS + c16 * 16) = val; }
-            __syncthreads();
-            { const int i = tid >> 2, seg = tid & 3, pos = pos0 + i;
-              const int hi = (pos + hh < SEQ) ? pos + hh : SEQ, lo = (pos - hh > 0) ? pos - hh : 0; const float inv = 1.0f / (float)(hi - lo);
-#pragma unroll
-              for (int gq = 0; gq < 4; ++gq) { const int cb = (seg * 32 + gq * 8) * 2;
-                  float s[8];
-#pragma unroll
-                  for (int e = 0; e < 8; ++e) s[e] = 0.f;
-                  for (int j = -hh; j < hh; ++j) { const u32x4 rw = *(const LAS u32x4*)(Z + (i + 8 + j) * MXS + cb);
-                      s[0] += bflo(rw.x); s[1] += bfhi(rw.x); s[2] += bflo(rw.y); s[3] += bfhi(rw.y); s[4] += bflo(rw.z); s[5] += bfhi(rw.z); s[6] += bflo(rw.w); s[7] += bfhi(rw.w); }
-                  const u32x4 zc = *(const LAS u32x4*)(Z + (i + 8) * MXS + cb);
-                  u32x4 o; o.x = pk2(s[0] * inv - bflo(zc.x), s[1] * inv - bfhi(zc.x)); o.y = pk2(s[2] * inv - bflo(zc.y), s[3] * inv - bfhi(zc.y));
-                  o.z = pk2(s[4] * inv - bflo(zc.z), s[5] * inv - bfhi(zc.z)); o.w = pk2(s[6] * inv - bflo(zc.w), s[7] * inv - bfhi(zc.w));
-                  *(LAS u32x4*)(Y + i * MXS + cb) = o; }
-            }
-            __syncthreads();
-            f32x4 acc[8]; mm128(X, Y, w, fr, fq, acc);
+            f32x4 acc[8]; mm128<false>(Wl, B0, w, fr, fq, acc);
             const int i = 16 * w + fr; const float* pp = psc + gi * 128 + fq * 4; bf16* op = AB + (size_t)(r0 + i) * D + 512 + gi * 128 + fq * 4;
 #pragma unroll
             for (int db = 0; db < 8; ++db) { const f32x4 sc = *(const f32x4*)(pp + db * 16); const f32x4 r = acc[db] * sc;
                 u32x2 o; o.x = pk2(r[0], r[1]); o.y = pk2(r[2], r[3]); *(u32x2*)(op + db * 16) = o; }
-            __syncthreads();
+            if (!fixed) __syncthreads();
         }
     }
+    __syncthreads();
 }
 
 __device__ __forceinline__ void conv_phase(const Frame& F) {
     const bf16* T = (const bf16*)(F.ws + WS_T); const bf16* GB = (const bf16*)(F.ws + WS_GB); bf16* CV = (bf16*)(F.ws + WS_GB);
     const float* cw = F.in[11];
-    for (int item = blockIdx.x * NTHR + F.tid; item < M * 128; item += F.G * NTHR) {
-        const int row = item >> 7, c8 = (item & 127) * 8, pos = row & (SEQ - 1);
-        const size_t o = (size_t)row * D + c8;
-        const u32x4 z4 = (u32x4){0u, 0u, 0u, 0u};
-        const u32x4 t1 = *(const u32x4*)(T + o), t0 = pos > 0 ? *(const u32x4*)(T + o - D) : z4, t2 = pos < SEQ - 1 ? *(const u32x4*)(T + o + D) : z4, gb = *(const u32x4*)(GB + o);
-        const f32x4 w0a = *(const f32x4*)(cw + c8), w0b = *(const f32x4*)(cw + c8 + 4), w1a = *(const f32x4*)(cw + D + c8), w1b = *(const f32x4*)(cw + D + c8 + 4),
-                    w2a = *(const f32x4*)(cw + 2 * D + c8), w2b = *(const f32x4*)(cw + 2 * D + c8 + 4);
-        const f32x4 a0 = (f32x4){bflo(t0.x), bfhi(t0.x), bflo(t0.y), bfhi(t0.y)}, b0 = (f32x4){bflo(t0.z), bfhi(t0.z), bflo(t0.w), bfhi(t0.w)};
-        const f32x4 a1 = (f32x4){bflo(t1.x), bfhi(t1.x), bflo(t1.y), bfhi(t1.y)}, b1 = (f32x4){bflo(t1.z), bfhi(t1.z), bflo(t1.w), bfhi(t1.w)};
-        const f32x4 a2 = (f32x4){bflo(t2.x), bfhi(t2.x), bflo(t2.y), bfhi(t2.y)}, b2 = (f32x4){bflo(t2.z), bfhi(t2.z), bflo(t2.w), bfhi(t2.w)};
-        const f32x4 ga = (f32x4){bflo(gb.x), bfhi(gb.x), bflo(gb.y), bfhi(gb.y)}, gbb = (f32x4){bflo(gb.z), bfhi(gb.z), bflo(gb.w), bfhi(gb.w)};
-        const f32x4 ra = ga * (a0 * w0a + a1 * w1a + a2 * w2a), rb = gbb * (b0 * w0b + b1 * w1b + b2 * w2b);
-        u32x4 ov; ov.x = pk2(ra[0], ra[1]); ov.y = pk2(ra[2], ra[3]); ov.z = pk2(rb[0], rb[1]); ov.w = pk2(rb[2], rb[3]);
-        *(u32x4*)(CV + o) = ov;
+    constexpr int R = 4;
+    const int c8 = (F.tid & 127) * 8, rsub = F.tid >> 7;
+    const f32x4 w0a = *(const f32x4*)(cw + c8), w0b = *(const f32x4*)(cw + c8 + 4), w1a = *(const f32x4*)(cw + D + c8), w1b = *(const f32x4*)(cw + D + c8 + 4),
+                w2a = *(const f32x4*)(cw + 2 * D + c8), w2b = *(const f32x4*)(cw + 2 * D + c8 + 4);
+    const u32x4 z4 = (u32x4){0u, 0u, 0u, 0u};
+    for (int rb = blockIdx.x * 16; rb < M; rb += F.G * 16) {
+        const int r0 = rb + rsub * R; const int pos0 = r0 & (SEQ - 1);
+        const size_t o0 = (size_t)r0 * D + c8;
+        u32x4 t[R + 2], gb[R];
+        t[0] = pos0 > 0 ? *(const u32x4*)(T + o0 - D) : z4;
+#pragma unroll
+        for (int k = 0; k < R; ++k) { t[k + 1] = *(const u32x4*)(T + o0 + (size_t)k * D); gb[k] = *(const u32x4*)(GB + o0 + (size_t)k * D); }
+        t[R + 1] = (pos0 + R < SEQ) ? *(const u32x4*)(T + o0 + (size_t)R * D) : z4;
+#pragma unroll
+        for (int k = 0; k < R; ++k) { const u32x4 t0 = t[k], t1 = t[k + 1], t2 = t[k + 2], g = gb[k];
+            const f32x4 a0 = (f32x4){bflo(t0.x), bfhi(t0.x), bflo(t0.y), bfhi(t0.y)}, b0 = (f32x4){bflo(t0.z), bfhi(t0.z), bflo(t0.w), bfhi(t0.w)};
+            const f32x4 a1 = (f32x4){bflo(t1.x), bfhi(t1.x), bflo(t1.y), bfhi(t1.y)}, b1 = (f32x4){bflo(t1.z), bfhi(t1.z), bflo(t1.w), bfhi(t1.w)};
+            const f32x4 a2 = (f32x4){bflo(t2.x), bfhi(t2.x), bflo(t2.y), bfhi(t2.y)}, b2 = (f32x4){bflo(t2.z), bfhi(t2.z), bflo(t2.w), bfhi(t2.w)};
+            const f32x4 ga = (f32x4){bflo(g.x), bfhi(g.x), bflo(g.y), bfhi(g.y)}, gbb = (f32x4){bflo(g.z), bfhi(g.z), bflo(g.w), bfhi(g.w)};
+            const f32x4 ra = ga * (a0 * w0a + a1 * w1a + a2 * w2a), rb2 = gbb * (b0 * w0b + b1 * w1b + b2 * w2b);
+            u32x4 ov; ov.x = pk2(ra[0], ra[1]); ov.y = pk2(ra[2], ra[3]); ov.z = pk2(rb2[0], rb2[1]); ov.w = pk2(rb2[2], rb2[3]);
+            *(u32x4*)(CV + o0 + (size_t)k * D) = ov; }
     }
 }
 
@@ -561,34 +613,35 @@
 
     volatile LAS unsigned* bst = (volatile LAS unsigned*)(F.lds + LDS_BYTES - 64);
     if (F.tid < 16) bst[F.tid] = 0u;
+    __syncthreads();
     unsigned* barw = (unsigned*)ws;
-    if (bid == 0) for (int i = F.tid; i < XCD_BAR_WORDS; i += NTHR) __hip_atomic_store(barw + i, 0u, __ATOMIC_RELAXED, __HIP_MEMORY_SCOPE_AGENT);
+    const XcdBarrier xbar = xcd_barrier_post(barw, bst);
+    if (args.ws == nullptr) grid.sync();
     p0_prologue(F);
-    grid.sync();
-    const XcdBarrier xbar = xcd_barrier_post(barw, bst);
 #define GRID_BAR() xcd_barrier(xbar)
+    GRID_BAR();
     { pg8::Gemm g{HN, (const bf16*)(ws + WS_W1), M, AB_IN, D}; pg8::StaticOrder S; S.init(M, AB_IN, F.G, bid);
       pg8::EpiAct E{(bf16*)(ws + WS_HC), AB_IN, 4};
       pg8::gemm_phase<pg8::EpiAct, pg8::StaticOrder, true, true>(F.lds, g, S, E); }
+    { const int nfull = ((M / 256) * (AB_IN / 256)) % F.G;
+      if (nfull == 0) convert_weights(F, 1, bid * NWAVES + F.wave, F.G * NWAVES);
+      else if (bid >= nfull) convert_weights(F, 1, (bid - nfull) * NWAVES + F.wave, (F.G - nfull) * NWAVES); }
     GRID_BAR();
     mixer_phase(F);
     GRID_BAR();
-    { pg8::Gemm g{HN, (const bf16*)(ws + WS_WO0), M, D, D}; pg8::StaticOrder S; S.init(M, D, F.G, bid);
+    { pg8::Gemm g{(const bf16*)(ws + WS_AB), (const bf16*)(ws + WS_WO0), M, D, D}; pg8::StaticOrder S; S.init(M, D, F.G, bid);
       pg8::EpiStats E{MB, PART};
       pg8::gemm_phase<pg8::EpiStats, pg8::StaticOrder, true, true>(F.lds, g, S, E); }
     GRID_BAR();
-    norm_phase<1>(F, nullptr, ng + 1 * D, ng + 2 * D);
+    norm_phase<2>(F, ng + 0 * D, ng + 1 * D, ng + 2 * D);
     GRID_BAR();
     { pg8::Gemm g{HN, (const bf16*)(ws + WS_WGU0), M, 2 * FF, D}; pg8::StaticOrder S; S.init(M, 2 * FF, F.G, bid);
-      pg8::EpiSwiglu E{HF, FF, false};
+      pg8::EpiSwiglu E{HF, FF};
       pg8::gemm_phase<pg8::EpiSwiglu, pg8::StaticOrder, true, true>(F.lds, g, S, E); }
-    GRID_BAR();
-#ifdef PROBE_P5
-    { pg8::Gemm g{HN, (const bf16*)(ws + WS_WGU0), M, 2 * FF, D}; pg8::StaticOrder S; S.init(M, 2 * FF, F.G, bid);
-      pg8::EpiSwiglu E{HF, FF, (PROBE_P5 == 2) && (args.out != nullptr)};
-      pg8::gemm_phase<pg8::EpiSwiglu, pg8::StaticOrder, true, true>(F.lds, g, S, E); }
-    GRID_BAR();
-#endif
+    { const int nfull = ((M / 256) * (2 * FF / 256)) % F.G;
+      if (nfull == 0) convert_weights(F, 2, bid * NWAVES + F.wave, F.G * NWAVES);
+      else if (bid >= nfull) convert_weights(F, 2, (bid - nfull) * NWAVES + F.wave, (F.G - nfull) * NWAVES); }
+    GRID_BAR();
     { pg8::Gemm g{HF, (const bf16*)(ws + WS_WD0), M, D, FF}; pg8::StaticOrder S; S.init(M, D, F.G, bid);
       pg8::EpiStats E{MB, PART};
       pg8::gemm_phase<pg8::EpiStats, pg8::StaticOrder, true, true>(F.lds, g, S, E); }
@@ -608,7 +661,7 @@
     norm_phase<2>(F, ng + 4 * D, ng + 5 * D, ng + 6 * D);
     GRID_BAR();
     { pg8::Gemm g{HN, (const bf16*)(ws + WS_WGU1), M, 2 * FF, D}; pg8::StaticOrder S; S.init(M, 2 * FF, F.G, bid);
-      pg8::EpiSwiglu E{HF, FF, false};
+      pg8::EpiSwiglu E{HF, FF};
       pg8::gemm_phase<pg8::EpiSwiglu, pg8::StaticOrder, true, true>(F.lds, g, S, E); }
     GRID_BAR();
     { pg8::Gemm g{HF, (const bf16*)(ws + WS_WD1), M, D, FF}; pg8::StaticOrder S; S.init(M, D, F.G, bid);
@@ -627,9 +680,10 @@
         if (hipFuncSetAttribute((const void*)mk_fwd, hipFuncAttributeMaxDynamicSharedMemorySize, LDS_BYTES) != hipSuccess) { fprintf(stderr, "kernel_launch: hipFuncSetAttribute failed\n"); grid = -1; return; }
         if (hipOccupancyMaxActiveBlocksPerMultiprocessor(&per_cu, (const void*)mk_fwd, NTHR, LDS_BYTES) != hipSuccess || per_cu < 1) { fprintf(stderr, "kernel_launch: occupancy query says %d\n", per_cu); per_cu = 1; }
         (void)hipGetLastError();
-        grid = cus;
+        grid = cus - (cus % 8);
     }
     if (grid < 0) return;
+    if (hipMemsetAsync(d_ws, 0, XCD_BAR_WORDS * 4, stream) != hipSuccess) { fprintf(stderr, "kernel_launch: memset failed\n"); return; }
     Args a{};
     for (int i = 0; i < 16; ++i) a.in[i] = (const float*)d_in[i];
     a.out = (float*)d_out; a.ws = (unsigned char*)d_ws;
```

Result: faster. 2.392 ms (-4.6%).
